# Optimization experiments

Measured on AMD Instinct MI355X. Metric: run time of the kernel, lower is better.

## Reference

```python
"""Hybrid bidirectional encoder layer with parallel head groups (Hymba-style).

One combined input projection feeds two token mixers side by side:
  * differential softmax attention (Diff-Transformer) with partial rotary,
  * chunked spatial-gating MLP (gMLP) with a full 128x128 position-mixing
    matrix per channel group.
Their outputs are concatenated over head groups and passed through one output
projection. This is followed by a gated MLP with a centred depthwise conv
(width 3) before the activation, and a Gemma-3n style per-layer input
embedding add. There is one final RMSNorm.

Inputs:  x (BATCH, SEQ, D_MODEL) f32, p (DEPTH, BATCH, SEQ, 256) f32,
         positions (BATCH, SEQ) int32, plus per-layer stacked parameters.
Output:  (BATCH, SEQ, D_MODEL)
"""
import math
import jax, jax.numpy as jnp
from jax import lax

D_MODEL = 2048
BATCH = 4
SEQ = 2048
DEPTH = 1

D_MIX = D_MODEL
ATTN_WIDTH = D_MIX // 2
GMLP_WIDTH = D_MIX - ATTN_WIDTH
ATTN_HEAD_DIM = 128
N_ATTN_HEADS = ATTN_WIDTH // ATTN_HEAD_DIM
DIFF_HALF = ATTN_HEAD_DIM // 2
ROPE_DIM = DIFF_HALF // 4
ROPE_THETA = 500000.0
N_GMLP_HEADS = 8
GMLP_HEAD_DIM = GMLP_WIDTH // N_GMLP_HEADS
CHUNK = 128
Q_BLOCK = 128
QK_WIDTH = N_ATTN_HEADS * 2 * DIFF_HALF
IN_WIDTH = 2 * QK_WIDTH + ATTN_WIDTH + 2 * GMLP_WIDTH
D_FF = 5632
CONV_WIDTH = 3
PLE_DIM = 256
EPS = 1e-6


def rms_norm(x, g):
    xf = x.astype(jnp.float32)
    y = xf * lax.rsqrt(jnp.mean(xf * xf, axis=-1, keepdims=True) + EPS)
    return (y * g.astype(jnp.float32)).astype(x.dtype)


def layer_norm(x, g, b):
    xf = x.astype(jnp.float32)
    mu = jnp.mean(xf, axis=-1, keepdims=True)
    var = jnp.mean(jnp.square(xf - mu), axis=-1, keepdims=True)
    y = (xf - mu) * lax.rsqrt(var + EPS)
    return (y * g.astype(jnp.float32) + b.astype(jnp.float32)).astype(x.dtype)


def rope_tables(positions, dtype):
    inv_freq = ROPE_THETA ** (-jnp.arange(0, ROPE_DIM, 2, dtype=jnp.float32) / ROPE_DIM)
    ang = positions.astype(jnp.float32)[..., None] * inv_freq
    cos = jnp.cos(ang)[:, :, None, None, :].astype(dtype)
    sin = jnp.sin(ang)[:, :, None, None, :].astype(dtype)
    return cos, sin


def apply_partial_rope(t, cos, sin):
    half = ROPE_DIM // 2
    r1 = t[..., :half]
    r2 = t[..., half:ROPE_DIM]
    rotated = jnp.concatenate([r1 * cos - r2 * sin, r2 * cos + r1 * sin], axis=-1)
    return jnp.concatenate([rotated, t[..., ROPE_DIM:]], axis=-1)


def diff_attention(q, k, v, lam, lambda_init, g_subln):
    B, S = q.shape[0], q.shape[1]
    nb = S // Q_BLOCK
    scale = DIFF_HALF ** -0.5
    qb = q.reshape(B, nb, Q_BLOCK, N_ATTN_HEADS, 2, DIFF_HALF).transpose(1, 0, 2, 3, 4, 5)

    def block(qi):
        s = jnp.einsum('bqhcd,bkhcd->bhcqk', qi, k).astype(jnp.float32) * scale
        pr = jax.nn.softmax(s, axis=-1)
        a = pr[:, :, 0] - lam * pr[:, :, 1]
        return jnp.einsum('bhqk,bkhd->bqhd', a.astype(v.dtype), v)

    o = lax.map(block, qb)
    o = o.transpose(1, 0, 2, 3, 4).reshape(B, S, N_ATTN_HEADS, ATTN_HEAD_DIM)
    o = rms_norm(o, g_subln) * (1.0 - lambda_init)
    return o.reshape(B, S, ATTN_WIDTH)


def spatial_gating(u, v, ln_g, ln_b, w_s, b_s):
    B, S = u.shape[0], u.shape[1]
    u = jax.nn.gelu(u, approximate=False)
    v = layer_norm(jax.nn.gelu(v, approximate=False), ln_g, ln_b)
    vc = v.reshape(B, S // CHUNK, CHUNK, N_GMLP_HEADS, GMLP_HEAD_DIM)
    mixed = jnp.einsum('hpq,bcqhd->bcphd', w_s, vc) + b_s.T[None, None, :, :, None]
    return u * mixed.reshape(B, S, GMLP_WIDTH)


def conv_glu_ffn(x, w_up, conv_w, conv_b, w_down):
    h = x @ w_up
    hp = jnp.pad(h, ((0, 0), (1, 1), (0, 0)))
    h = hp[:, :-2] * conv_w[0] + hp[:, 1:-1] * conv_w[1] + hp[:, 2:] * conv_w[2] + conv_b
    g, u = jnp.split(h, 2, axis=-1)
    return (jax.nn.silu(g) * u) @ w_down


def setup_inputs(seed: int = 0) -> dict:
    key = jax.random.key(seed)
    ks = jax.random.split(key, 24)
    f32 = jnp.float32
    nrm = lambda k, shape, s: jax.random.normal(k, shape, f32) * s
    gain = lambda k, shape: 1.0 + 0.05 * jax.random.normal(k, shape, f32)
    L = DEPTH
    x = jax.random.normal(ks[0], (BATCH, SEQ, D_MODEL), f32)
    p = jax.random.normal(ks[1], (DEPTH, BATCH, SEQ, PLE_DIM), f32)
    positions = jnp.broadcast_to(jnp.arange(SEQ, dtype=jnp.int32), (BATCH, SEQ))
    return {
        "x": x,
        "p": p,
        "positions": positions,
        "g_mix": gain(ks[2], (L, D_MODEL)),
        "w_in": nrm(ks[3], (L, D_MODEL, IN_WIDTH), D_MODEL ** -0.5),
        "lambda_q1": nrm(ks[4], (L, DIFF_HALF), 0.1),
        "lambda_k1": nrm(ks[5], (L, DIFF_HALF), 0.1),
        "lambda_q2": nrm(ks[6], (L, DIFF_HALF), 0.1),
        "lambda_k2": nrm(ks[7], (L, DIFF_HALF), 0.1),
        "g_subln": gain(ks[8], (L, ATTN_HEAD_DIM)),
        "gmlp_ln_g": gain(ks[9], (L, GMLP_WIDTH)),
        "gmlp_ln_b": nrm(ks[10], (L, GMLP_WIDTH), 0.02),
        "w_spatial": nrm(ks[11], (L, N_GMLP_HEADS, CHUNK, CHUNK), CHUNK ** -0.5),
        "b_spatial": gain(ks[12], (L, N_GMLP_HEADS, CHUNK)),
        "w_out": nrm(ks[13], (L, D_MIX, D_MODEL), D_MIX ** -0.5),
        "g_ffn": gain(ks[14], (L, D_MODEL)),
        "w_up": nrm(ks[15], (L, D_MODEL, 2 * D_FF), D_MODEL ** -0.5),
        "conv_w": nrm(ks[16], (L, CONV_WIDTH, 2 * D_FF), CONV_WIDTH ** -0.5),
        "conv_b": nrm(ks[17], (L, 2 * D_FF), 0.02),
        "w_down": nrm(ks[18], (L, D_FF, D_MODEL), D_FF ** -0.5),
        "g_ple": gain(ks[19], (L, D_MODEL)),
        "w_ple_gate": nrm(ks[20], (L, D_MODEL, D_MODEL), D_MODEL ** -0.5),
        "w_ple_up": nrm(ks[21], (L, PLE_DIM, D_MODEL), PLE_DIM ** -0.5),
        "g_final": gain(ks[22], (D_MODEL,)),
    }


def reference(x, p, positions, g_mix, w_in, lambda_q1, lambda_k1, lambda_q2, lambda_k2,
              g_subln, gmlp_ln_g, gmlp_ln_b, w_spatial, b_spatial, w_out, g_ffn,
              w_up, conv_w, conv_b, w_down, g_ple, w_ple_gate, w_ple_up, g_final):
    B, S = x.shape[0], x.shape[1]
    cos, sin = rope_tables(positions, x.dtype)
    h = x
    for i in range(DEPTH):
        a = rms_norm(h, g_mix[i])
        z = a @ w_in[i]
        o0, o1, o2, o3 = QK_WIDTH, 2 * QK_WIDTH, 2 * QK_WIDTH + ATTN_WIDTH, 2 * QK_WIDTH + ATTN_WIDTH + GMLP_WIDTH
        q = z[..., :o0].reshape(B, S, N_ATTN_HEADS, 2, DIFF_HALF)
        k = z[..., o0:o1].reshape(B, S, N_ATTN_HEADS, 2, DIFF_HALF)
        v = z[..., o1:o2].reshape(B, S, N_ATTN_HEADS, ATTN_HEAD_DIM)
        gu = z[..., o2:o3]
        gv = z[..., o3:]
        q = apply_partial_rope(q, cos, sin)
        k = apply_partial_rope(k, cos, sin)
        lambda_init = 0.8 - 0.6 * math.exp(-0.3 * i)
        lam = (jnp.exp(jnp.sum(lambda_q1[i].astype(jnp.float32) * lambda_k1[i].astype(jnp.float32)))
               - jnp.exp(jnp.sum(lambda_q2[i].astype(jnp.float32) * lambda_k2[i].astype(jnp.float32)))
               + lambda_init)
        attn_out = diff_attention(q, k, v, lam, lambda_init, g_subln[i])
        gmlp_out = spatial_gating(gu, gv, gmlp_ln_g[i], gmlp_ln_b[i],
                                  w_spatial[i], b_spatial[i])
        mix = jnp.concatenate([attn_out, gmlp_out], axis=-1)
        h = h + mix @ w_out[i]
        h = h + conv_glu_ffn(rms_norm(h, g_ffn[i]), w_up[i], conv_w[i], conv_b[i], w_down[i])
        gate = jax.nn.sigmoid(rms_norm(h, g_ple[i]) @ w_ple_gate[i])
        h = h + (p[i] @ w_ple_up[i]) * gate
    return rms_norm(h, g_final)
```

## Files before the change

kernel.hip:

```cpp
#include <hip/hip_runtime.h>
#include <cstdio>
#include <cstdint>

#ifndef MK_N_LAUNCHES
#define MK_N_LAUNCHES 1
#endif

#define LAS __attribute__((address_space(3)))
#define GAS __attribute__((address_space(1)))
typedef unsigned short bf16_t;
typedef short bf16x8 __attribute__((ext_vector_type(8)));
typedef short s16x4 __attribute__((ext_vector_type(4)));
typedef float f32x4 __attribute__((ext_vector_type(4)));
typedef float f32x2 __attribute__((ext_vector_type(2)));
typedef float f32x16 __attribute__((ext_vector_type(16)));
typedef unsigned u32x4 __attribute__((ext_vector_type(4)));
typedef unsigned u32x2 __attribute__((ext_vector_type(2)));
typedef __bf16 bf16x2_t __attribute__((ext_vector_type(2)));

constexpr int DM = 2048, NBATCH = 4, SEQ = 2048, MTOK = NBATCH * SEQ;
constexpr int NIN = 5120, PARTW = 1024, DFF = 5632, NUP = 2 * DFF, PLE = 256, NHEAD = 8;
constexpr float EPS = 1e-6f;
constexpr float LOG2E = 1.4426950408889634f;
constexpr float C2 = 0.125f * LOG2E;
constexpr float LAMBDA_INIT = 0.2f;

constexpr size_t MiB = 1u << 20;
constexpr size_t WS_CTL = 0, CTL_ZERO_BYTES = 64 * 1024;
constexpr size_t WS_ROPE = 1 * MiB;
constexpr size_t WS_LNST = 2 * MiB;
constexpr size_t WS_SSQ  = 3 * MiB;
constexpr size_t WS_WPUT = 4 * MiB;
constexpr size_t WS_PB   = 5 * MiB;
constexpr size_t WS_HALO = 9 * MiB;
constexpr size_t WS_WINT = 16 * MiB;
constexpr size_t WS_WOUTT = 36 * MiB;
constexpr size_t WS_WUPT = 44 * MiB;
constexpr size_t WS_WDT  = 88 * MiB;
constexpr size_t WS_WGT  = 110 * MiB;
constexpr size_t WS_A    = 118 * MiB;
constexpr size_t WS_H    = 150 * MiB;
constexpr size_t WS_UPB  = 182 * MiB;
constexpr size_t WS_QKVUG = 214 * MiB;
constexpr size_t PART_ELEMS = (size_t)MTOK * PARTW;
constexpr size_t WS_MIX  = 294 * MiB;
constexpr size_t WS_ACT  = 214 * MiB;
constexpr size_t WS_END  = 326 * MiB;
static_assert(WS_ACT + (size_t)MTOK * DFF * 2 <= WS_END && WS_MIX + (size_t)MTOK * DM * 2 <= WS_END, "ws map");

constexpr int CW_BAR = 1024;
constexpr int CW_PANEL = 8192;
constexpr int CW_QA = 4608, CW_QB = 5120, CW_DONE1 = 192, CW_DONE4 = 256;

constexpr int RING_BYTES = 131072;
constexpr int XLDS_OFF = RING_BYTES;
constexpr int LDS_BYTES = 147456;
constexpr int LDSCTL_OFF = LDS_BYTES - 512;
constexpr int CONV_LDS_PER_WAVE = 64 * 65 * 4;
static_assert(XLDS_OFF + 8192 <= LDSCTL_OFF && 8 * CONV_LDS_PER_WAVE <= LDSCTL_OFF, "lds map");

__device__ __forceinline__ unsigned f2bf(float f) { unsigned u = __builtin_bit_cast(unsigned, f); return (u + 0x7fffu + ((u >> 16) & 1u)) >> 16; }
__device__ __forceinline__ unsigned pk2(float lo, float hi) { f32x2 v = {lo, hi}; bf16x2_t b = __builtin_convertvector(v, bf16x2_t); return __builtin_bit_cast(unsigned, b); }
__device__ __forceinline__ float bf2f(unsigned short b) { return __builtin_bit_cast(float, (unsigned)b << 16); }
__device__ __forceinline__ float wave_sum(float v) {
#pragma unroll
    for (int o = 1; o < 64; o <<= 1) v += __shfl_xor(v, o);
    return v;
}
#define LDS_WAIT() asm volatile("s_waitcnt lgkmcnt(0)" ::: "memory")
#define VM_WAIT() asm volatile("s_waitcnt vmcnt(0)" ::: "memory")

__device__ __forceinline__ int fresh_lane() { int l; asm volatile("v_mbcnt_lo_u32_b32 %0, -1, 0\n\tv_mbcnt_hi_u32_b32 %0, -1, %0" : "=v"(l)); return l; }
namespace pg8 {
constexpr int BM = 256, BK = 64, HALF = 128, HTB = HALF * BK * 2, STAGE_BYTES = 8 * HTB, NXCD = 8, WGM = 8;
__host__ __device__ __forceinline__ int lds_byte(int r, int c) { const int st = (r >> 4) * 2 + (c >> 5), rr = r & 15, cc = c & 31, ob = rr * 64 + cc * 2; return st * 1024 + (ob ^ (((ob >> 9) & 1) << 5)); }
__host__ __device__ __forceinline__ void stage_rc(int b, int& R, int& C) { const int st = b / 1024, sb = b % 1024, swz = sb ^ (((sb >> 9) & 1) << 5); R = (st >> 1) * 16 + swz / 64; C = (st & 1) * 32 + (swz % 64) / 2; }
__host__ __device__ __forceinline__ int perm32(int rho) { const int n = rho >> 4, i = rho & 15; return 8 * (i >> 2) + 4 * n + (i & 3); }

struct Unit { int pm, pn; };
struct Gemm { const bf16_t* A; const bf16_t* Bt; int M, N, K; };

struct StaticOrder {
    int nM, nN, nwg, G, c;
    __host__ __device__ void init(int M, int N, int G_, int c_) { nM = M / BM; nN = N / BM; nwg = nM * nN; G = G_; c = c_; }
    __host__ __device__ bool next(int i, Unit& u) const {
        const long L = (long)i * G + c; if (L >= nwg) return false;
        int wgid = (int)L; { const int q = nwg / NXCD, r = nwg % NXCD, xcd = wgid % NXCD, off = wgid / NXCD; wgid = (xcd < r ? xcd * (q + 1) : r * (q + 1) + (xcd - r) * q) + off; }
        const int nig = WGM * nN, gid = wgid / nig, fm = gid * WGM, gsz = (nM - fm) < WGM ? (nM - fm) : WGM;
        u.pm = fm + ((wgid % nig) % gsz); u.pn = (wgid % nig) / gsz; return true;
    }
    __device__ __forceinline__ void a_ready(const Unit&) const {}
    __device__ __forceinline__ void done(const Unit&) const {}
};

struct SmallOrder {
    int first, stride, count;
    __device__ __forceinline__ bool next(int i, Unit& u) const { if (i >= count) return false; const int v = first + i * stride; u.pm = v >> 3; u.pn = v & 7; return true; }
    __device__ __forceinline__ void a_ready(const Unit&) const {}
    __device__ __forceinline__ void done(const Unit&) const {}
};

__device__ __forceinline__ f32x2 gelu_pk(f32x2 v) {
    const f32x2 av = __builtin_elementwise_abs(v), d = av * 0.2316418882f + 1.0f;
    f32x2 t; t.x = __builtin_amdgcn_rcpf(d.x); t.y = __builtin_amdgcn_rcpf(d.y);
    f32x2 q = t * 0.5307027145f + (-0.7265760135f); q = q * t + 0.7107068705f; q = q * t + (-0.142248368f); q = q * t + 0.127414796f; q = q * t;
    const f32x2 s = (v * v) * (-0.72134752044f);
    f32x2 e; e.x = __builtin_amdgcn_exp2f(s.x); e.y = __builtin_amdgcn_exp2f(s.y);
    const f32x2 m = v * (q * e), r = v - m;
    f32x2 o; o.x = v.x < 0.f ? m.x : r.x; o.y = v.y < 0.f ? m.y : r.y; return o;
}
__device__ __forceinline__ f32x4 gelu4(f32x4 v) { const f32x2 a = gelu_pk((f32x2){v[0], v[1]}), b = gelu_pk((f32x2){v[2], v[3]}); return (f32x4){a.x, a.y, b.x, b.y}; }
__device__ __forceinline__ u32x4 pack8(f32x4 v0, f32x4 v1) { u32x4 w; w.x = pk2(v0[0], v0[1]); w.y = pk2(v0[2], v0[3]); w.z = pk2(v1[0], v1[1]); w.w = pk2(v1[2], v1[3]); return w; }
__device__ __forceinline__ float dot4(f32x4 a) { return (a[0] * a[0] + a[1] * a[1]) + (a[2] * a[2] + a[3] * a[3]); }
__device__ __forceinline__ float sum4(f32x4 a) { return (a[0] + a[1]) + (a[2] + a[3]); }
__device__ __forceinline__ f32x4 shfl_xor4(f32x4 v, int m) { return (f32x4){__shfl_xor(v[0], m), __shfl_xor(v[1], m), __shfl_xor(v[2], m), __shfl_xor(v[3], m)}; }


struct EpiIn {
    static constexpr bool PERM = true, AFTER_DRAIN = false;
    bf16_t* qkvug; const float* rope; float* lnstat;
    __device__ __forceinline__ void operator()(f32x4 (&acc)[2][2][4][2], const Unit& u, int wr, int wc, int fr, int fq) const {
        const int t = u.pn >> 2, colt = (u.pn & 3) * BM;
        bf16_t* base = qkvug + (size_t)t * PART_ELEMS;
        const int row0 = u.pm * BM + wr * 64 + fr, col0 = colt + wc * 32 + 8 * fq;
        if (t <= 1) {
            const float sc = (t == 0) ? C2 : 1.0f;
            const bool rotw = ((wc & 1) == 0);
            const float sgn = (fq == 0) ? -1.0f : 1.0f;
#pragma unroll
            for (int ai = 0; ai < 2; ++ai)
#pragma unroll
                for (int m = 0; m < 4; ++m) {
                    const int row = row0 + ai * HALF + m * 16;
                    f32x4 c0 = {1.f, 1.f, 1.f, 1.f}, c1 = c0, s0 = {0.f, 0.f, 0.f, 0.f}, s1 = s0;
                    if (rotw) { const float* rp = rope + (size_t)row * 16; c0 = *(const f32x4*)(rp); c1 = *(const f32x4*)(rp + 4); s0 = *(const f32x4*)(rp + 8); s1 = *(const f32x4*)(rp + 12); }
#pragma unroll
                    for (int bj = 0; bj < 2; ++bj) {
                        f32x4 v0 = acc[ai][bj][m][0], v1 = acc[ai][bj][m][1];
                        if (rotw) {
                            const f32x4 p0 = shfl_xor4(v0, 16), p1 = shfl_xor4(v1, 16);
                            const f32x4 r0 = v0 * c0 + (p0 * s0) * sgn, r1 = v1 * c1 + (p1 * s1) * sgn;
                            if (fq < 2) { v0 = r0; v1 = r1; }
                        }
                        v0 = v0 * sc; v1 = v1 * sc;
                        *(u32x4*)(base + (size_t)row * PARTW + col0 + bj * HALF) = pack8(v0, v1);
                    }
                }
        } else if (t == 2) {
#pragma unroll
            for (int ai = 0; ai < 2; ++ai)
#pragma unroll
                for (int m = 0; m < 4; ++m) {
                    const int row = row0 + ai * HALF + m * 16;
#pragma unroll
                    for (int bj = 0; bj < 2; ++bj) *(u32x4*)(base + (size_t)row * PARTW + col0 + bj * HALF) = pack8(acc[ai][bj][m][0], acc[ai][bj][m][1]);
                }
        } else {
#pragma unroll
            for (int ai = 0; ai < 2; ++ai)
#pragma unroll
                for (int m = 0; m < 4; ++m) {
                    const int row = row0 + ai * HALF + m * 16;
                    float s = 0.f, q = 0.f;
#pragma unroll
                    for (int bj = 0; bj < 2; ++bj) {
                        const f32x4 v0 = gelu4(acc[ai][bj][m][0]), v1 = gelu4(acc[ai][bj][m][1]);
                        s += sum4(v0) + sum4(v1); q += dot4(v0) + dot4(v1);
                        *(u32x4*)(base + (size_t)row * PARTW + col0 + bj * HALF) = pack8(v0, v1);
                    }
                    if (t == 4) {
                        s += __shfl_xor(s, 16); s += __shfl_xor(s, 32); q += __shfl_xor(q, 16); q += __shfl_xor(q, 32);
                        if (fq == 0) *(f32x2*)(lnstat + ((size_t)row * 16 + (u.pn & 3) * 4 + wc) * 2) = (f32x2){s, q};
                    }
                }
        }
    }
};

struct EpiBf16 {
    static constexpr bool PERM = true, AFTER_DRAIN = false;
    bf16_t* C; int ldc;
    __device__ __forceinline__ void operator()(f32x4 (&acc)[2][2][4][2], const Unit& u, int wr, int wc, int fr, int fq) const {
        const int row0 = u.pm * BM + wr * 64 + fr, col0 = u.pn * BM + wc * 32 + 8 * fq;
#pragma unroll
        for (int ai = 0; ai < 2; ++ai)
#pragma unroll
            for (int m = 0; m < 4; ++m) { bf16_t* rowp = C + (size_t)(row0 + ai * HALF + m * 16) * ldc + col0;
#pragma unroll
                for (int bj = 0; bj < 2; ++bj) *(u32x4*)(rowp + bj * HALF) = pack8(acc[ai][bj][m][0], acc[ai][bj][m][1]); }
    }
};
struct EpiF32 {
    static constexpr bool PERM = true, AFTER_DRAIN = false;
    float* C; int ldc;
    __device__ __forceinline__ void operator()(f32x4 (&acc)[2][2][4][2], const Unit& u, int wr, int wc, int fr, int fq) const {
        const int row0 = u.pm * BM + wr * 64 + fr, col0 = u.pn * BM + wc * 32 + 8 * fq;
#pragma unroll
        for (int ai = 0; ai < 2; ++ai)
#pragma unroll
            for (int m = 0; m < 4; ++m) { float* rowp = C + (size_t)(row0 + ai * HALF + m * 16) * ldc + col0;
#pragma unroll
                for (int bj = 0; bj < 2; ++bj) { *(f32x4*)(rowp + bj * HALF) = acc[ai][bj][m][0]; *(f32x4*)(rowp + bj * HALF + 4) = acc[ai][bj][m][1]; } }
    }
};

__device__ __forceinline__ void unpack8(u32x4 w, f32x4& a, f32x4& b) {
    a = (f32x4){__builtin_bit_cast(float, w.x << 16), __builtin_bit_cast(float, w.x & 0xffff0000u), __builtin_bit_cast(float, w.y << 16), __builtin_bit_cast(float, w.y & 0xffff0000u)};
    b = (f32x4){__builtin_bit_cast(float, w.z << 16), __builtin_bit_cast(float, w.z & 0xffff0000u), __builtin_bit_cast(float, w.w << 16), __builtin_bit_cast(float, w.w & 0xffff0000u)};
}
template <int MODE>
struct EpiResid {
    static constexpr bool PERM = true, AFTER_DRAIN = false;
    const void* base; bf16_t* out; float* ssq; const float* sd0; const float* gmix;
    __device__ __forceinline__ void operator()(f32x4 (&acc)[2][2][4][2], const Unit& u, int wr, int wc, int fr, int fq) const {
        const int row0 = u.pm * BM + wr * 64 + fr, col0 = u.pn * BM + wc * 32 + 8 * fq;
        f32x4 gi[2][2];
        if (MODE == 2) {
#pragma unroll
            for (int bj = 0; bj < 2; ++bj)
#pragma unroll
                for (int n = 0; n < 2; ++n) { const f32x4 gq = *(const f32x4*)(gmix + col0 + bj * HALF + 4 * n);
#pragma unroll
                    for (int j = 0; j < 4; ++j) gi[bj][n][j] = (gq[j] != 0.f) ? __builtin_amdgcn_rcpf(gq[j]) : 0.f; }
        }
#pragma unroll
        for (int ai = 0; ai < 2; ++ai)
#pragma unroll
            for (int m = 0; m < 4; ++m) {
                const int row = row0 + ai * HALF + m * 16; float ss = 0.f;
                float sd = 1.f; if (MODE == 2) sd = sd0[row];
#pragma unroll
                for (int bj = 0; bj < 2; ++bj) {
                    const size_t off = (size_t)row * DM + col0 + bj * HALF;
                    f32x4 b0, b1;
                    if (MODE == 0) { b0 = *(const f32x4*)((const float*)base + off); b1 = *(const f32x4*)((const float*)base + off + 4); }
                    else { unpack8(*(const u32x4*)((const bf16_t*)base + off), b0, b1); if (MODE == 2) { b0 = b0 * sd * gi[bj][0]; b1 = b1 * sd * gi[bj][1]; } }
                    const f32x4 h0 = b0 + acc[ai][bj][m][0], h1 = b1 + acc[ai][bj][m][1];
                    ss += dot4(h0) + dot4(h1);
                    *(u32x4*)(out + off) = pack8(h0, h1);
                }
                ss += __shfl_xor(ss, 16); ss += __shfl_xor(ss, 32);
                if (fq == 0) unsafeAtomicAdd(ssq + row, ss);
            }
    }
};

template <bool FUSED>
struct EpiPle {
    static constexpr bool PERM = true, AFTER_DRAIN = false;
    const bf16_t* h; const bf16_t* upb; float* out; const float* ssq_in; float* ssq; unsigned* cnt; const float* gfin;
    __device__ __forceinline__ void operator()(f32x4 (&acc)[2][2][4][2], const Unit& u, int wr, int wc, int fr, int fq) const {
        const int row0 = u.pm * BM + wr * 64 + fr, col0 = u.pn * BM + wc * 32 + 8 * fq;
#pragma unroll
        for (int ai = 0; ai < 2; ++ai)
#pragma unroll
            for (int m = 0; m < 4; ++m) {
                const int row = row0 + ai * HALF + m * 16; float ss = 0.f;
                const float rs = __builtin_amdgcn_rsqf(ssq_in[row] * (1.0f / DM) + EPS) * (-LOG2E);
#pragma unroll
                for (int bj = 0; bj < 2; ++bj) {
                    const size_t off = (size_t)row * DM + col0 + bj * HALF;
                    f32x4 hb[2], ub[2]; unpack8(*(const u32x4*)(h + off), hb[0], hb[1]); unpack8(*(const u32x4*)(upb + off), ub[0], ub[1]);
#pragma unroll
                    for (int n = 0; n < 2; ++n) {
                        const f32x4 z = acc[ai][bj][m][n] * rs;
                        f32x4 gt;
#pragma unroll
                        for (int j = 0; j < 4; ++j) gt[j] = __builtin_amdgcn_rcpf(1.0f + __builtin_amdgcn_exp2f(z[j]));
                        const f32x4 h3 = hb[n] + ub[n] * gt;
                        if (FUSED) acc[ai][bj][m][n] = h3; else *(f32x4*)(out + off + 4 * n) = h3;
                        ss += dot4(h3);
                    }
                }
                ss += __shfl_xor(ss, 16); ss += __shfl_xor(ss, 32);
                if (fq == 0) unsafeAtomicAdd(ssq + row, ss);
                asm volatile("" ::: "memory");
            }
        if (FUSED) {
            asm volatile("s_waitcnt vmcnt(0)" ::: "memory");
            unsigned* pc = cnt + 64 * u.pm;
            if ((threadIdx.x & 63) == 0) (void)__hip_atomic_fetch_add(pc, 1u, __ATOMIC_RELAXED, __HIP_MEMORY_SCOPE_AGENT);
            { unsigned sp = 0;
              while ((unsigned)__builtin_amdgcn_readfirstlane((int)__hip_atomic_load(pc, __ATOMIC_RELAXED, __HIP_MEMORY_SCOPE_AGENT)) < 64u) { __builtin_amdgcn_s_sleep(2); if (++sp > (1u << 20)) break; } }
            f32x4 gf[2][2];
#pragma unroll
            for (int bj = 0; bj < 2; ++bj)
#pragma unroll
                for (int n = 0; n < 2; ++n) gf[bj][n] = *(const f32x4*)(gfin + col0 + bj * HALF + 4 * n);
#pragma unroll
            for (int ai = 0; ai < 2; ++ai)
#pragma unroll
                for (int m = 0; m < 4; ++m) {
                    const int row = row0 + ai * HALF + m * 16;
                    float tot = 0.f; if (fq == 0) tot = unsafeAtomicAdd(ssq + row, 0.0f);
                    tot = __shfl(tot, fr);
                    const float rn = __builtin_amdgcn_rsqf(tot * (1.0f / DM) + EPS);
#pragma unroll
                    for (int bj = 0; bj < 2; ++bj)
#pragma unroll
                        for (int n = 0; n < 2; ++n) *(f32x4*)(out + (size_t)row * DM + col0 + bj * HALF + 4 * n) = acc[ai][bj][m][n] * rn * gf[bj][n];
                }
        }
    }
};

__device__ __forceinline__ float dpp_ror1(float v) { float r; asm volatile("s_nop 1\n\tv_mov_b32_dpp %0, %1 row_ror:1 row_mask:0xf bank_mask:0xf" : "=v"(r) : "v"(v)); return r; }
__device__ __forceinline__ float dpp_rol1(float v) { float r; asm volatile("s_nop 1\n\tv_mov_b32_dpp %0, %1 row_ror:15 row_mask:0xf bank_mask:0xf" : "=v"(r) : "v"(v)); return r; }
__device__ __forceinline__ f32x4 ror4(f32x4 v) { return (f32x4){dpp_ror1(v[0]), dpp_ror1(v[1]), dpp_ror1(v[2]), dpp_ror1(v[3])}; }
__device__ __forceinline__ f32x4 rol4(f32x4 v) { return (f32x4){dpp_rol1(v[0]), dpp_rol1(v[1]), dpp_rol1(v[2]), dpp_rol1(v[3])}; }
__device__ __forceinline__ void dpp_rot8(f32x4& pv, f32x4& nx, const f32x4& sp, const f32x4& sn) {
    float p0, p1, p2, p3, n0, n1, n2, n3;
    asm volatile("s_nop 1\n\t"
                 "v_mov_b32_dpp %0, %8 row_ror:1 row_mask:0xf bank_mask:0xf\n\t"
                 "v_mov_b32_dpp %1, %9 row_ror:1 row_mask:0xf bank_mask:0xf\n\t"
                 "v_mov_b32_dpp %2, %10 row_ror:1 row_mask:0xf bank_mask:0xf\n\t"
                 "v_mov_b32_dpp %3, %11 row_ror:1 row_mask:0xf bank_mask:0xf\n\t"
                 "v_mov_b32_dpp %4, %12 row_ror:15 row_mask:0xf bank_mask:0xf\n\t"
                 "v_mov_b32_dpp %5, %13 row_ror:15 row_mask:0xf bank_mask:0xf\n\t"
                 "v_mov_b32_dpp %6, %14 row_ror:15 row_mask:0xf bank_mask:0xf\n\t"
                 "v_mov_b32_dpp %7, %15 row_ror:15 row_mask:0xf bank_mask:0xf"
                 : "=&v"(p0), "=&v"(p1), "=&v"(p2), "=&v"(p3), "=&v"(n0), "=&v"(n1), "=&v"(n2), "=&v"(n3)
                 : "v"(sp[0]), "v"(sp[1]), "v"(sp[2]), "v"(sp[3]), "v"(sn[0]), "v"(sn[1]), "v"(sn[2]), "v"(sn[3]));
    pv = (f32x4){p0, p1, p2, p3}; nx = (f32x4){n0, n1, n2, n3};
}
__device__ __forceinline__ f32x4 fma4(f32x4 a, f32x4 b, f32x4 c) { return (f32x4){__builtin_fmaf(a[0], b[0], c[0]), __builtin_fmaf(a[1], b[1], c[1]), __builtin_fmaf(a[2], b[2], c[2]), __builtin_fmaf(a[3], b[3], c[3])}; }
struct EpiConvGlu {
    static constexpr bool PERM = true, AFTER_DRAIN = false;
    bf16_t* act; float* halo; const float* ssq_in; const float* cw; const float* cb; LAS unsigned char* xl;
    __device__ __forceinline__ void operator()(f32x4 (&acc)[2][2][4][2], const Unit& u, int wr, int wc, int fr, int fq) const {
        const int row0 = u.pm * BM + wr * 64 + fr, cc0 = wc * 32 + 8 * fq;
#pragma unroll
        for (int ai = 0; ai < 2; ++ai)
#pragma unroll
            for (int m = 0; m < 4; ++m) {
                const float rs = __builtin_amdgcn_rsqf(ssq_in[row0 + ai * HALF + m * 16] * (1.0f / DM) + EPS);
#pragma unroll
                for (int bj = 0; bj < 2; ++bj)
#pragma unroll
                    for (int n = 0; n < 2; ++n) acc[ai][bj][m][n] = acc[ai][bj][m][n] * rs;
            }
#ifndef NO_CONV2
        LAS float* XF = (LAS float*)xl;
        LAS float* XL = (LAS float*)(xl + 4096);
#pragma unroll
        for (int ai = 0; ai < 2; ++ai) {
            const int run = ai * 2 + wr;
#pragma unroll
            for (int bj = 0; bj < 2; ++bj)
#pragma unroll
                for (int n = 0; n < 2; ++n) {
                    const int col = bj * HALF + cc0 + 4 * n;
                    if (fr == 0) *(LAS f32x4*)(XF + run * 256 + col) = acc[ai][bj][0][n];
                    if (fr == 15) *(LAS f32x4*)(XL + run * 256 + col) = acc[ai][bj][3][n];
                }
        }
        {
            float* hb = halo + (size_t)u.pm * 4 * NUP + (size_t)u.pn * BM;
            if (wr == 0 && fr < 2) {
#pragma unroll
                for (int bj = 0; bj < 2; ++bj)
#pragma unroll
                    for (int n = 0; n < 2; ++n) *(f32x4*)(hb + (size_t)fr * NUP + bj * HALF + cc0 + 4 * n) = acc[0][bj][0][n];
            }
            if (wr == 1 && fr >= 14) {
#pragma unroll
                for (int bj = 0; bj < 2; ++bj)
#pragma unroll
                    for (int n = 0; n < 2; ++n) *(f32x4*)(hb + (size_t)(fr - 12) * NUP + bj * HALF + cc0 + 4 * n) = acc[1][bj][3][n];
            }
        }
        asm volatile("s_waitcnt lgkmcnt(0)" ::: "memory"); __builtin_amdgcn_s_barrier(); asm volatile("" ::: "memory");
#else
        LAS float* XF = (LAS float*)xl; LAS float* XL = (LAS float*)(xl + 4096);
#endif
#ifndef NO_CONV3
        const int chbase = u.pn * HALF + cc0;
#pragma unroll
        for (int bj = 0; bj < 2; ++bj) {
#pragma unroll
            for (int n = 0; n < 2; ++n) {
                const int ch = bj * DFF + chbase + 4 * n, col = bj * HALF + cc0 + 4 * n;
                const f32x4 w0 = *(const f32x4*)(cw + ch), w1 = *(const f32x4*)(cw + NUP + ch), w2 = *(const f32x4*)(cw + 2 * NUP + ch), bb = *(const f32x4*)(cb + ch);
#pragma unroll
                for (int ai = 0; ai < 2; ++ai) {
                    const int run = ai * 2 + wr;
                    f32x4 hp = {0.f, 0.f, 0.f, 0.f}, hn = {0.f, 0.f, 0.f, 0.f};
                    if (run > 0) hp = *(const LAS f32x4*)(XL + (run - 1) * 256 + col);
                    if (run < 3) hn = *(const LAS f32x4*)(XF + (run + 1) * 256 + col);
                    f32x4 pv[4], nx[4];
#pragma unroll
                    for (int m = 0; m < 4; ++m) {
                        const f32x4 old = acc[ai][bj][m][n];
                        const f32x4 below = (m > 0) ? acc[ai][bj][m > 0 ? m - 1 : 0][n] : hp;
                        const f32x4 above = (m < 3) ? acc[ai][bj][m < 3 ? m + 1 : 3][n] : hn;
                        dpp_rot8(pv[m], nx[m], (fr == 15) ? below : old, (fr == 0) ? above : old);
                    }
#pragma unroll
                    for (int m = 0; m < 4; ++m) acc[ai][bj][m][n] = fma4(w2, nx[m], fma4(w1, acc[ai][bj][m][n], fma4(w0, pv[m], bb)));
                    asm volatile("" : "+v"(acc[ai][bj][0][n]), "+v"(acc[ai][bj][1][n]), "+v"(acc[ai][bj][2][n]), "+v"(acc[ai][bj][3][n]));
                    __builtin_amdgcn_sched_barrier(0);
                }
            }
        }
#else
        const int chbase = u.pn * HALF + cc0;
#endif
#pragma unroll
        for (int ai = 0; ai < 2; ++ai)
#pragma unroll
            for (int m = 0; m < 4; ++m) {
                const int row = row0 + ai * HALF + m * 16;
                f32x4 o[2];
#pragma unroll
                for (int n = 0; n < 2; ++n) { const f32x4 gq = acc[ai][0][m][n], uq = acc[ai][1][m][n];
#pragma unroll
                    for (int j = 0; j < 4; ++j) o[n][j] = gq[j] * __builtin_amdgcn_rcpf(1.0f + __builtin_amdgcn_exp2f(gq[j] * (-LOG2E))) * uq[j]; }
                *(u32x4*)(act + (size_t)row * DFF + chbase) = pack8(o[0], o[1]);
            }
    }
};

template <class Epi, class Sched, bool ALIGN_EPI = false, bool SP2 = false>
__device__ __forceinline__ void gemm_phase(LAS unsigned char* lds, const Gemm g, const Sched& S, const Epi& E, int tid_bias = 0) {
    const int wid = __builtin_amdgcn_readfirstlane((int)(threadIdx.x >> 6)) + tid_bias, lane = fresh_lane(), tid = wid * 64 + lane, wr = wid >> 2, wc = wid & 3, fr = lane & 15, fq = lane >> 4;
    const int K = g.K, nt = K / BK;
    unsigned voffA[2], voffB[2];
#pragma unroll
    for (int i = 0; i < 2; ++i) { int R, C; stage_rc(tid * 16 + i * 8192, R, C); const int Rb = Epi::PERM ? ((R & ~31) + perm32(R & 31)) : R;
        voffA[i] = (unsigned)(R * K + C) * 2u; voffB[i] = (unsigned)(Rb * K + C) * 2u; }
    const size_t kstep = (size_t)(BK * 2);
    const size_t hstep = (size_t)HALF * K * 2;
    const size_t tstep = 2 * hstep;
    const unsigned ldsw = (unsigned)wid * 1024u;
    const int aoff = lds_byte(wr * 64 + fr, fq * 8), boff = lds_byte(wc * 32 + fr, fq * 8);
#define PG8_SA(b, h) (((b) * 2 + (h)) * HTB)
#define PG8_SB(b, h) ((4 + (b) * 2 + (h)) * HTB)
#define PG8_STAGE(bufoff, gbase, voff) do { _Pragma("unroll") for (int _i = 0; _i < 2; ++_i) \
        __builtin_amdgcn_global_load_lds((const unsigned*)((const char*)(gbase) + (voff)[_i]), (LAS unsigned*)(lds + (bufoff) + ldsw + _i * 8192), 16, 0, 0); } while (0)
#define PG8_LDA(dst, b, h) do { _Pragma("unroll") for (int m = 0; m < 4; ++m) _Pragma("unroll") for (int k = 0; k < 2; ++k) dst[m][k] = *(const LAS bf16x8*)(lds + PG8_SA(b, h) + aoff + m * 2048 + k * 1024); } while (0)
#define PG8_LDB(dst, b, h) do { _Pragma("unroll") for (int n = 0; n < 2; ++n) _Pragma("unroll") for (int k = 0; k < 2; ++k) dst[n][k] = *(const LAS bf16x8*)(lds + PG8_SB(b, h) + boff + n * 2048 + k * 1024); } while (0)
#define PG8_MMA(ai, bj, At, Bt) do { __builtin_amdgcn_s_setprio(1); _Pragma("unroll") for (int m = 0; m < 4; ++m) _Pragma("unroll") for (int n = 0; n < 2; ++n) _Pragma("unroll") for (int k = 0; k < 2; ++k) \
        acc[ai][bj][m][n] = __builtin_amdgcn_mfma_f32_16x16x32_bf16(Bt[n][k], At[m][k], acc[ai][bj][m][n], 0, 0, 0); __builtin_amdgcn_s_setprio(0); } while (0)
#define PG8_WAIT_V(n) asm volatile("s_waitcnt vmcnt(" #n ")" ::: "memory")
#define PG8_WAIT_L(n) asm volatile("s_waitcnt lgkmcnt(" #n ")" ::: "memory")
#define PG8_BAR __builtin_amdgcn_s_barrier()
#define PG8_SCHED __builtin_amdgcn_sched_barrier(0)
    Unit cur, nxt; int ui = 0;
    if (!S.next(0, cur)) return;
    f32x4 acc[2][2][4][2];
#pragma unroll
    for (int a = 0; a < 2; ++a)
#pragma unroll
        for (int b = 0; b < 2; ++b)
#pragma unroll
            for (int m = 0; m < 4; ++m)
#pragma unroll
                for (int n = 0; n < 2; ++n) acc[a][b][m][n] = (f32x4){0.f, 0.f, 0.f, 0.f};
    bf16x8 At[4][2], B0[2][2], B1[2][2];
    const char* cA = (const char*)g.A + (size_t)cur.pm * tstep; const char* cB = (const char*)g.Bt + (size_t)cur.pn * tstep;
    S.a_ready(cur);
    if constexpr (SP2) {
        PG8_STAGE(PG8_SB(0, 0), cB, voffB); PG8_STAGE(PG8_SB(0, 1), cB + hstep, voffB); PG8_STAGE(PG8_SA(0, 0), cA, voffA); PG8_STAGE(PG8_SA(0, 1), cA + hstep, voffA);
        if (wr == 1) PG8_BAR;
        PG8_WAIT_V(2); PG8_BAR;
        PG8_STAGE(PG8_SB(1, 0), cB + kstep, voffB); PG8_STAGE(PG8_SA(1, 0), cA + kstep, voffA); PG8_STAGE(PG8_SB(1, 1), cB + hstep + kstep, voffB);
        PG8_WAIT_V(6); PG8_BAR;
    } else {
        PG8_STAGE(PG8_SB(0, 0), cB, voffB); PG8_STAGE(PG8_SA(0, 0), cA, voffA); PG8_STAGE(PG8_SB(0, 1), cB + hstep, voffB); PG8_STAGE(PG8_SA(0, 1), cA + hstep, voffA);
        if (wr == 1) PG8_BAR;
        PG8_WAIT_V(4); PG8_BAR;
        PG8_STAGE(PG8_SB(1, 0), cB + kstep, voffB); PG8_STAGE(PG8_SA(1, 0), cA + kstep, voffA); PG8_STAGE(PG8_SB(1, 1), cB + hstep + kstep, voffB);
        PG8_WAIT_V(6); PG8_BAR;
    }
    for (;;) {
        const bool has_next = S.next(ui + 1, nxt);
        const char* nA = has_next ? (const char*)g.A + (size_t)nxt.pm * tstep : cA; const char* nB = has_next ? (const char*)g.Bt + (size_t)nxt.pn * tstep : cB;
        for (int t = 0; t < nt; t += 2) {
            const bool last = (t == nt - 2);
            const char* a1 = cA + (size_t)(t + 1) * kstep;
            const char* a2 = last ? nA : cA + (size_t)(t + 2) * kstep; const char* b2 = last ? nB : cB + (size_t)(t + 2) * kstep;
            const char* a3 = a2 + kstep; const char* b3 = b2 + kstep;
            if (last && has_next) S.a_ready(nxt);
            if constexpr (SP2) {
            PG8_LDB(B0, 0, 0); PG8_LDB(B1, 0, 1); PG8_SCHED; PG8_LDA(At, 0, 0); PG8_STAGE(PG8_SA(1, 1), a1 + hstep, voffA);
            PG8_WAIT_V(8); PG8_WAIT_L(0); PG8_BAR; PG8_MMA(0, 0, At, B0); PG8_MMA(0, 1, At, B1); PG8_BAR; PG8_SCHED;
            PG8_LDA(At, 0, 1); PG8_STAGE(PG8_SB(0, 0), b2, voffB); PG8_STAGE(PG8_SB(0, 1), b2 + hstep, voffB); PG8_STAGE(PG8_SA(0, 0), a2, voffA);
            PG8_WAIT_V(8); PG8_WAIT_L(0); PG8_BAR; PG8_MMA(1, 0, At, B0); PG8_MMA(1, 1, At, B1); PG8_BAR; PG8_SCHED;
            PG8_LDB(B0, 1, 0); PG8_LDB(B1, 1, 1); PG8_SCHED; PG8_LDA(At, 1, 0); PG8_STAGE(PG8_SA(0, 1), a2 + hstep, voffA);
            PG8_WAIT_V(8); PG8_WAIT_L(0); PG8_BAR; PG8_MMA(0, 0, At, B0); PG8_MMA(0, 1, At, B1); PG8_BAR; PG8_SCHED;
            PG8_LDA(At, 1, 1); PG8_STAGE(PG8_SB(1, 0), b3, voffB); PG8_STAGE(PG8_SB(1, 1), b3 + hstep, voffB); PG8_STAGE(PG8_SA(1, 0), a3, voffA);
            PG8_WAIT_V(8); PG8_WAIT_L(0); PG8_BAR; PG8_MMA(1, 0, At, B0); PG8_MMA(1, 1, At, B1); PG8_BAR; PG8_SCHED;
            } else {
            PG8_LDB(B0, 0, 0); PG8_SCHED; PG8_LDA(At, 0, 0); PG8_STAGE(PG8_SA(1, 1), a1 + hstep, voffA);
            PG8_WAIT_L(8); PG8_BAR; PG8_WAIT_L(0); PG8_MMA(0, 0, At, B0); PG8_BAR; PG8_SCHED;
            PG8_LDB(B1, 0, 1); PG8_STAGE(PG8_SB(0, 0), b2, voffB);
            PG8_BAR; PG8_WAIT_L(0); PG8_MMA(0, 1, At, B1); PG8_BAR;
            PG8_LDA(At, 0, 1); PG8_STAGE(PG8_SA(0, 0), a2, voffA);
            PG8_BAR; PG8_WAIT_L(0); PG8_MMA(1, 0, At, B0); PG8_BAR; PG8_SCHED;
            PG8_STAGE(PG8_SB(0, 1), b2 + hstep, voffB);
            PG8_WAIT_V(6); PG8_BAR; PG8_MMA(1, 1, At, B1); PG8_BAR;
            PG8_LDB(B0, 1, 0); PG8_SCHED; PG8_LDA(At, 1, 0); PG8_STAGE(PG8_SA(0, 1), a2 + hstep, voffA);
            PG8_WAIT_L(8); PG8_BAR; PG8_WAIT_L(0); PG8_MMA(0, 0, At, B0); PG8_BAR; PG8_SCHED;
            PG8_LDB(B1, 1, 1); PG8_STAGE(PG8_SB(1, 0), b3, voffB);
            PG8_BAR; PG8_WAIT_L(0); PG8_MMA(0, 1, At, B1); PG8_BAR;
            PG8_LDA(At, 1, 1); PG8_STAGE(PG8_SA(1, 0), a3, voffA);
            PG8_BAR; PG8_WAIT_L(0); PG8_MMA(1, 0, At, B0); PG8_BAR; PG8_SCHED;
            PG8_STAGE(PG8_SB(1, 1), b3 + hstep, voffB);
            PG8_WAIT_V(6); PG8_BAR; PG8_MMA(1, 1, At, B1); PG8_BAR;
            }
        }
        if constexpr (ALIGN_EPI) { if (wr == 0) PG8_BAR; }
        if constexpr (!Epi::AFTER_DRAIN) { const int l2 = fresh_lane(); E(acc, cur, wr, wc, l2 & 15, l2 >> 4); S.done(cur); }
        if (!has_next) break;
#pragma unroll
        for (int a = 0; a < 2; ++a)
#pragma unroll
            for (int b = 0; b < 2; ++b)
#pragma unroll
                for (int m = 0; m < 4; ++m)
#pragma unroll
                    for (int n = 0; n < 2; ++n) acc[a][b][m][n] = (f32x4){0.f, 0.f, 0.f, 0.f};
        cur = nxt; cA = nA; cB = nB; ++ui;
        if constexpr (ALIGN_EPI) { if (wr == 1) PG8_BAR; }
    }
    PG8_WAIT_V(0);
    if constexpr (!ALIGN_EPI) { if (wr == 0) PG8_BAR; }
    PG8_BAR;
#undef PG8_SA
#undef PG8_SB
#undef PG8_STAGE
#undef PG8_LDA
#undef PG8_LDB
#undef PG8_MMA
#undef PG8_WAIT_V
#undef PG8_WAIT_L
#undef PG8_BAR
#undef PG8_SCHED
}
}

#define XB_TMO      128
#define XB_XCNT(j)  (256  + 64 * (j))
#define XB_XSUB(j)  (1280 + 64 * (j))
#define XB_XGEN(j)  (2304 + 64 * (j))
#define XB_TOP      3328
#define XB_TOPGEN   3392
#define XCD_BAR_WORDS 3456
#define XB_SPIN_CAP (1u << 18)
__device__ __forceinline__ unsigned xb_ld(unsigned* p)              { return __hip_atomic_load(p, __ATOMIC_RELAXED, __HIP_MEMORY_SCOPE_AGENT); }
__device__ __forceinline__ unsigned xb_add(unsigned* p, unsigned v) { return __hip_atomic_fetch_add(p, v, __ATOMIC_RELAXED, __HIP_MEMORY_SCOPE_AGENT); }
__device__ __forceinline__ unsigned xb_xcc_id() { return (unsigned)__builtin_amdgcn_s_getreg((3 << 11) | 20) & 0xFu; }
#define XB_SPIN(cond, bar) do { unsigned _sp = 0; while (cond) { __builtin_amdgcn_s_sleep(1); \
    if ((++_sp & 255u) == 0u) { if (xb_ld(&(bar)[XB_TMO])) break; if (_sp > XB_SPIN_CAP) { atomicAdd(&(bar)[XB_TMO], 1u); break; } } } } while (0)
struct XcdBarrier { unsigned* bar; unsigned x; volatile LAS unsigned* st; };
__device__ __forceinline__ XcdBarrier xcd_barrier_post(unsigned* bar, volatile LAS unsigned* st) {
    XcdBarrier b; b.bar = bar; b.x = xb_xcc_id(); b.st = st;
    if (threadIdx.x == 0) (void)xb_add(&bar[XB_XCNT(b.x)], 1u);
    return b;
}
__device__ __forceinline__ void xcd_barrier_complete(unsigned* bar, unsigned x, unsigned& nloc, unsigned& nx) {
    const unsigned G = gridDim.x * gridDim.y * gridDim.z;
    unsigned sum, cnt, mine, sp = 0u;
    for (;;) {
        sum = 0u; cnt = 0u; mine = 0u;
#pragma unroll
        for (unsigned j = 0; j < 16; ++j) { const unsigned c = xb_ld(&bar[XB_XCNT(j)]); sum += c; cnt += (c > 0u) ? 1u : 0u; mine = (j == x) ? c : mine; }
        if (sum == G) break;
        __builtin_amdgcn_s_sleep(1);
        if ((++sp & 255u) == 0u) { if (xb_ld(&bar[XB_TMO])) break; if (sp > XB_SPIN_CAP) { atomicAdd(&bar[XB_TMO], 1u); break; } }
    }
    nloc = mine > 0u ? mine : 1u; nx = cnt > 0u ? cnt : 1u;
}
__device__ __forceinline__ void xcd_barrier(const XcdBarrier& b) {
    asm volatile("s_waitcnt vmcnt(0)" ::: "memory");
    __syncthreads();
    if (threadIdx.x == 0) {
        unsigned* bar = b.bar;
        __builtin_amdgcn_s_waitcnt(0);
        unsigned nloc = b.st[0], nx = b.st[1];
        if (nloc == 0u) { xcd_barrier_complete(bar, b.x, nloc, nx); b.st[0] = nloc; b.st[1] = nx; }
        const unsigned old = xb_add(&bar[XB_XSUB(b.x)], 1u);
        const unsigned gen = old / nloc;
        if (old + 1u == (gen + 1u) * nloc) {
            __builtin_amdgcn_fence(__ATOMIC_RELEASE, "agent");
            asm volatile("s_waitcnt vmcnt(0)" ::: "memory");
            const unsigned og = xb_add(&bar[XB_TOP], 1u);
            const unsigned tg = og / nx;
            if (og + 1u == (tg + 1u) * nx) xb_add(&bar[XB_TOPGEN], 1u);
            else XB_SPIN(xb_ld(&bar[XB_TOPGEN]) == tg, bar);
            __builtin_amdgcn_fence(__ATOMIC_ACQUIRE, "agent");
            xb_add(&bar[XB_XGEN(b.x)], 1u);
            asm volatile("s_waitcnt vmcnt(0)" ::: "memory");
        } else {
            XB_SPIN(xb_ld(&bar[XB_XGEN(b.x)]) == gen, bar);
            __builtin_amdgcn_fence(__ATOMIC_ACQUIRE, "agent");
            asm volatile("s_waitcnt vmcnt(0)" ::: "memory");
        }
    }
    __syncthreads();
}

struct Frame {
    LAS unsigned char* lds;
    int tid, lane, wave, vcu, G;
    const float *x, *p; const int* pos;
    const float *g_mix, *w_in, *lq1, *lk1, *lq2, *lk2, *g_subln, *ln_g, *ln_b, *w_sp, *b_sp, *w_out, *g_ffn, *w_up, *conv_w, *conv_b, *w_down, *g_ple, *w_gate, *w_pup, *g_final;
    float* out; unsigned char* ws;
};

__device__ __forceinline__ void conv_load(const float* W, int N, int item, int lane, f32x4 (&v)[16]) {
    const int nblk = N / 64, kb = item / nblk, nb = item % nblk, k0 = 64 * kb, n0 = 64 * nb;
    const int lr = lane >> 4, lc = (lane & 15) * 4;
    const float* src = W + (size_t)(k0 + lr) * N + n0 + lc;
#pragma unroll
    for (int i = 0; i < 16; ++i) v[i] = __builtin_nontemporal_load((const f32x4*)(src + (size_t)(4 * i) * N));
}
template <int MODE>
__device__ __forceinline__ void conv_store(f32x4 (&v)[16], int K, int N, bf16_t* WT, LAS float* scr, int item, int lane, const float* gk = nullptr) {
    const int nblk = N / 64, kb = item / nblk, nb = item % nblk, k0 = 64 * kb, n0 = 64 * nb;
    const int lr = lane >> 4, lc = (lane & 15) * 4;
#pragma unroll
    for (int i = 0; i < 16; ++i) { if (gk) v[i] = v[i] * gk[k0 + 4 * i + lr];
        LAS float* d = scr + (4 * i + lr) * 65 + lc; d[0] = v[i][0]; d[1] = v[i][1]; d[2] = v[i][2]; d[3] = v[i][3]; }
    LDS_WAIT(); asm volatile("" ::: "memory");
    int r0 = n0;
    if (MODE == 1) { const int isu = n0 >= DFF ? 1 : 0, ch = n0 - isu * DFF; r0 = (ch >> 7) * 256 + isu * 128 + (ch & 127); }
    const int c = lane & 7;
#pragma unroll
    for (int j = 0; j < 8; ++j) { const int n = (lane >> 3) + 8 * j; const LAS float* sp = scr + (8 * c) * 65 + n;
        u32x4 o; o.x = pk2(sp[0], sp[65]); o.y = pk2(sp[2 * 65], sp[3 * 65]); o.z = pk2(sp[4 * 65], sp[5 * 65]); o.w = pk2(sp[6 * 65], sp[7 * 65]);
        *(u32x4*)(WT + (size_t)(r0 + n) * K + k0 + 8 * c) = o; }
    LDS_WAIT(); asm volatile("" ::: "memory");
}
template <int MODE>
__device__ __forceinline__ void conv_item(const float* W, int K, int N, bf16_t* WT, LAS float* scr, int item, int lane, const float* gk = nullptr) {
    f32x4 v[16]; conv_load(W, N, item, lane, v); conv_store<MODE>(v, K, N, WT, scr, item, lane, gk);
}
template <int MODE>
__device__ __forceinline__ void conv_pair(const float* W, int K, int N, bf16_t* WT, LAS float* scr, int item, int lane, const float* gk = nullptr) {
    f32x4 va[16], vb[16]; conv_load(W, N, item, lane, va); conv_load(W, N, item + 1, lane, vb);
    conv_store<MODE>(va, K, N, WT, scr, item, lane, gk); conv_store<MODE>(vb, K, N, WT, scr, item + 1, lane, gk);
}
constexpr int IT_OUT = (DM / 64) * (DM / 64), IT_UP = (DM / 64) * (NUP / 64), IT_DN = (DFF / 64) * (DM / 64), IT_G = IT_OUT;
constexpr int SEG_A_ITEMS = IT_OUT + IT_UP, SEG_B_ITEMS = IT_DN + IT_G;
__device__ __forceinline__ unsigned q_ld(unsigned* p) { return __hip_atomic_load(p, __ATOMIC_RELAXED, __HIP_MEMORY_SCOPE_AGENT); }
__device__ __forceinline__ unsigned q_add(unsigned* p, unsigned v) { return __hip_atomic_fetch_add(p, v, __ATOMIC_RELAXED, __HIP_MEMORY_SCOPE_AGENT); }
__device__ __forceinline__ void conv_drain(Frame& F, int seg, unsigned done_target) {
    LAS float* scr = (LAS float*)(F.lds + F.wave * CONV_LDS_PER_WAVE);
    unsigned char* ws = F.ws; unsigned* ctl = (unsigned*)(ws + WS_CTL);
    unsigned* q = ctl + (seg ? CW_QB : CW_QA); unsigned* dn = ctl + (seg ? CW_DONE4 : CW_DONE1);
    const int nit = seg ? SEG_B_ITEMS : SEG_A_ITEMS, per = nit / 8;
    const int home = (int)(blockIdx.x & 7);
    for (int ss = 0; ss < 8; ++ss) {
        const int sh = (home + ss) & 7; unsigned* qh = q + 64 * sh;
        for (;;) {
            if (done_target) { if ((unsigned)__builtin_amdgcn_readfirstlane((int)q_ld(dn)) >= done_target) return; }
            if ((int)__builtin_amdgcn_readfirstlane((int)q_ld(qh)) >= per) break;
            unsigned i0 = 0; if (F.lane == 0) i0 = q_add(qh, 2u);
            i0 = (unsigned)__builtin_amdgcn_readfirstlane((int)i0);
            if ((int)i0 >= per) break;
            { const int it = sh * per + (int)i0;
                if (seg == 0) { if (it < IT_OUT) conv_pair<0>(F.w_out, DM, DM, (bf16_t*)(ws + WS_WOUTT), scr, it, F.lane); else conv_pair<1>(F.w_up, DM, NUP, (bf16_t*)(ws + WS_WUPT), scr, it - IT_OUT, F.lane, F.g_ffn); }
                else { if (it < IT_DN) conv_pair<0>(F.w_down, DFF, DM, (bf16_t*)(ws + WS_WDT), scr, it, F.lane); else conv_pair<0>(F.w_gate, DM, DM, (bf16_t*)(ws + WS_WGT), scr, it - IT_DN, F.lane, F.g_ple); } }
        }
    }
}
static_assert(SEG_A_ITEMS % 16 == 0 && SEG_B_ITEMS % 16 == 0 && IT_OUT % 2 == 0 && IT_DN % 2 == 0, "queue shards / item pairs");
__device__ __forceinline__ void p0_prologue(Frame& F) {
    LAS float* scr = (LAS float*)(F.lds + F.wave * CONV_LDS_PER_WAVE);
    const int gw = F.vcu * 8 + F.wave, NGW = F.G * 8;
    unsigned char* ws = F.ws;
    constexpr int I_IN = (DM / 64) * (NIN / 64), I_PU = (PLE / 64) * (DM / 64);
    for (int it = gw; it < I_IN + I_PU; it += 2 * NGW) {
        const int it2 = it + NGW; const bool two = it2 < I_IN + I_PU;
        f32x4 va[16], vb[16];
        if (it < I_IN) conv_load(F.w_in, NIN, it, F.lane, va); else conv_load(F.w_pup, DM, it - I_IN, F.lane, va);
        if (two) { if (it2 < I_IN) conv_load(F.w_in, NIN, it2, F.lane, vb); else conv_load(F.w_pup, DM, it2 - I_IN, F.lane, vb); }
        if (it < I_IN) conv_store<0>(va, DM, NIN, (bf16_t*)(ws + WS_WINT), scr, it, F.lane); else conv_store<0>(va, PLE, DM, (bf16_t*)(ws + WS_WPUT), scr, it - I_IN, F.lane);
        if (two) { if (it2 < I_IN) conv_store<0>(vb, DM, NIN, (bf16_t*)(ws + WS_WINT), scr, it2, F.lane); else conv_store<0>(vb, PLE, DM, (bf16_t*)(ws + WS_WPUT), scr, it2 - I_IN, F.lane); }
    }
    bf16_t* A0 = (bf16_t*)(ws + WS_A);
    {
        f32x4 v[8], nv[8];
        int m = gw;
        if (m < MTOK) { const f32x4* xr = (const f32x4*)(F.x + (size_t)m * DM) + F.lane;
#pragma unroll
            for (int j = 0; j < 8; ++j) nv[j] = __builtin_nontemporal_load(xr + 64 * j); }
        for (; m < MTOK; m += NGW) {
#pragma unroll
            for (int j = 0; j < 8; ++j) v[j] = nv[j];
            if (m + NGW < MTOK) { const f32x4* xr = (const f32x4*)(F.x + (size_t)(m + NGW) * DM) + F.lane;
#pragma unroll
                for (int j = 0; j < 8; ++j) nv[j] = __builtin_nontemporal_load(xr + 64 * j); }
            float s = 0.f;
#pragma unroll
            for (int j = 0; j < 8; ++j) s += pg8::dot4(v[j]);
            const float sd = sqrtf(wave_sum(s) * (1.0f / DM) + EPS), rstd = 1.0f / sd;
            if (F.lane == 0) ((float*)(ws + WS_SSQ))[3 * MTOK + m] = sd;
            u32x2* o8 = (u32x2*)(A0 + (size_t)m * DM) + F.lane;
#pragma unroll
            for (int j = 0; j < 8; ++j) { const f32x4 gq = *((const f32x4*)F.g_mix + F.lane + 64 * j); const f32x4 y = v[j] * rstd * gq; u32x2 w; w.x = pk2(y[0], y[1]); w.y = pk2(y[2], y[3]); o8[64 * j] = w; }
        }
    }
    {
        const int gt = F.vcu * 512 + F.tid, NGT = F.G * 512;
        bf16_t* PB = (bf16_t*)(ws + WS_PB);
        for (int i = gt; i < MTOK * PLE / 4; i += NGT) { const f32x4 v = __builtin_nontemporal_load((const f32x4*)F.p + i); u32x2 w; w.x = pk2(v[0], v[1]); w.y = pk2(v[2], v[3]); *((u32x2*)PB + i) = w; }
        float* rope = (float*)(ws + WS_ROPE);
        for (int i = gt; i < MTOK * 8; i += NGT) {
            const int row = i >> 3, fi = i & 7;
            const float invf = (float)exp2(-(double)fi * (18.931568569324174 / 8.0));
            const float ang = (float)F.pos[row] * invf;
            const double a = (double)ang, kq = rint(a * 0.63661977236758134);
            const double r = fma(-kq, 1.5707963267948966, a) - kq * 6.123233995736766e-17;
            const double r2 = r * r;
            const double sn = r + r * r2 * (-1.0 / 6 + r2 * (1.0 / 120 + r2 * (-1.0 / 5040 + r2 * (1.0 / 362880 + r2 * (-1.0 / 39916800)))));
            const double cs = 1.0 + r2 * (-0.5 + r2 * (1.0 / 24 + r2 * (-1.0 / 720 + r2 * (1.0 / 40320 + r2 * (-1.0 / 3628800 + r2 * (1.0 / 479001600))))));
            const int qd = ((int)kq) & 3;
            const double sv = (qd == 0) ? sn : (qd == 1) ? cs : (qd == 2) ? -sn : -cs;
            const double cv = (qd == 0) ? cs : (qd == 1) ? -sn : (qd == 2) ? -cs : sn;
            rope[(size_t)row * 16 + fi] = (float)cv; rope[(size_t)row * 16 + 8 + fi] = (float)sv;
        }
        float* ssq = (float*)(ws + WS_SSQ);
        for (int i = gt; i < 3 * MTOK; i += NGT) ssq[i] = 0.f;
    }
}

__device__ __forceinline__ int crow(int r, int hi) { return (r & 3) + 8 * (r >> 2) + 4 * hi; }
__device__ __forceinline__ s16x4 vtr(const LAS unsigned char* p) { typedef short v4i16_t __attribute__((ext_vector_type(4))); return __builtin_bit_cast(s16x4, __builtin_amdgcn_ds_read_tr16_b64_v4i16((LAS v4i16_t*)p)); }
#define MF32(a, b, c) __builtin_amdgcn_mfma_f32_32x32x16_bf16((a), (b), (c), 0, 0, 0)
__device__ __forceinline__ void glds16(const void* gsrc, unsigned lds_dst) { unsigned keep;
    asm volatile("s_mov_b32 %0, m0\n\ts_mov_b32 m0, %2\n\ts_nop 0\n\tglobal_load_lds_dwordx4 %1, off\n\ts_mov_b32 m0, %0" : "=&s"(keep) : "v"(gsrc), "s"(lds_dst) : "memory"); }
constexpr float ATT_THR = 8.0f;
__device__ __forceinline__ float rowmax32(const f32x16& a, const f32x16& b) {
    float x = fmaxf(fmaxf(a[0], a[1]), a[2]), y = fmaxf(fmaxf(b[0], b[1]), b[2]);
#pragma unroll
    for (int r = 3; r < 15; r += 2) { x = fmaxf(fmaxf(x, a[r]), a[r + 1]); y = fmaxf(fmaxf(y, b[r]), b[r + 1]); }
    x = fmaxf(fmaxf(x, a[15]), fmaxf(y, b[15]));
    return fmaxf(x, __shfl_xor(x, 32));
}
__device__ __forceinline__ void att_qk(f32x16& n0, f32x16& n1, const LAS unsigned char* kb, const bf16x8 (&qr)[4]) {
    n0 = (f32x16){}; n1 = (f32x16){};
#pragma unroll
    for (int d0 = 0; d0 < 4; ++d0) {
        const bf16x8 a0 = *(const LAS bf16x8*)(kb + d0 * 2048), a1 = *(const LAS bf16x8*)(kb + d0 * 2048 + 512);
        n0 = MF32(a0, qr[d0], n0); n1 = MF32(a1, qr[d0], n1); }
}
__device__ __forceinline__ float fadd_s(float a, float b) { float r; asm("v_add_f32_e32 %0, %1, %2" : "=v"(r) : "v"(a), "v"(b)); return r; }
__device__ __forceinline__ float fmax3_s(float a, float b, float c) { float r; asm("v_max3_f32 %0, %1, %2, %3" : "=v"(r) : "v"(a), "v"(b), "v"(c)); return r; }
__device__ __forceinline__ float fmax_s(float a, float b) { float r; asm("v_max_f32_e32 %0, %1, %2" : "=v"(r) : "v"(a), "v"(b)); return r; }
#define ATT_SBAR() __builtin_amdgcn_sched_barrier(0)
#ifndef ATT_VPF
#define ATT_VPF 3
#endif
__device__ __forceinline__ u32x4 att_pack8(const f32x16& x, int b) { return (u32x4){pk2(x[b], x[b + 1]), pk2(x[b + 2], x[b + 3]), pk2(x[b + 4], x[b + 5]), pk2(x[b + 6], x[b + 7])}; }
template <bool TRACK, bool HAS_CUR, bool HAS_NEXT>
__device__ __forceinline__ void att_step(f32x16 (&o)[4], f32x16& e0, f32x16& e1, f32x16& c0, f32x16& c1, float& m, float& l, f32x16& negm,
                                         const bf16x8 (&qr)[4], const LAS unsigned char* kb_next, const LAS unsigned char* vb_prev, LAS float* wsf, int r32, int hi) {
    float mx0 = (TRACK && HAS_CUR) ? c0[0] : 0.f, mx1 = (TRACK && HAS_CUR) ? c1[0] : 0.f, s0 = e0[0], s1 = e1[0];
    {
        constexpr int VPF = TRACK ? 2 : ATT_VPF, NB = VPF + 1;
        s16x4 flo[NB], fhi[NB]; u32x4 pw;
#define ATT_VRD(i, slot) do { flo[slot] = vtr(vb_prev + ((((i) & 3) * 4) + ((i) >> 2)) * 1024); fhi[slot] = vtr(vb_prev + ((((i) & 3) * 4) + ((i) >> 2)) * 1024 + 512); } while (0)
#pragma unroll
        for (int i = 0; i < VPF; ++i) ATT_VRD(i, i);
#pragma unroll
        for (int i = 0; i < 16; ++i) {
            if (i + VPF < 16) ATT_VRD(i + VPF, (i + VPF) % NB);
            if ((i & 3) == 0) { const int ks = i >> 2; pw = (ks < 2) ? att_pack8(e0, 8 * (ks & 1)) : att_pack8(e1, 8 * (ks & 1)); }
            const bf16x8 vf = (bf16x8){flo[i % NB][0], flo[i % NB][1], flo[i % NB][2], flo[i % NB][3], fhi[i % NB][0], fhi[i % NB][1], fhi[i % NB][2], fhi[i % NB][3]};
            o[i & 3] = MF32(__builtin_bit_cast(bf16x8, pw), vf, o[i & 3]);
            if (TRACK && i > 0) { s0 = fadd_s(s0, e0[i]); s1 = fadd_s(s1, e1[i]); }
            if (TRACK && HAS_CUR && i > 0) { if (i & 1) mx0 = fmax3_s(mx0, c0[i], c1[i]); else mx1 = fmax3_s(mx1, c0[i], c1[i]); }
            ATT_SBAR();
        }
#undef ATT_VRD
    }
    if (!TRACK) {
#pragma unroll
        for (int i = 1; i < 16; ++i) { s0 = fadd_s(s0, e0[i]); s1 = fadd_s(s1, e1[i]); }
    }
    l += s0 + s1;
    if (HAS_CUR) {
        float rm = fmaxf(mx0, mx1); if (TRACK) rm = fmaxf(rm, __shfl_xor(rm, 32));
        if (TRACK && __any(rm > ATT_THR)) {
            const float dl = fmaxf(rm, 0.f), alpha = __builtin_amdgcn_exp2f(-dl); m += dl; l *= alpha;
#pragma unroll
            for (int r = 0; r < 16; ++r) { c0[r] -= dl; c1[r] -= dl; negm[r] = -m; }
            if (hi == 0) wsf[r32] = alpha;
            LDS_WAIT();
#pragma unroll
            for (int r = 0; r < 16; ++r) { const float ar = wsf[crow(r, hi)];
#pragma unroll
                for (int d = 0; d < 4; ++d) o[d][r] *= ar; }
        }
        ATT_SBAR();
        if (HAS_NEXT) {
            bf16x8 ka[2], kc[2];
            ka[0] = *(const LAS bf16x8*)(kb_next); kc[0] = *(const LAS bf16x8*)(kb_next + 512);
#pragma unroll
            for (int d0 = 0; d0 < 4; ++d0) {
                if (d0 < 3) { ka[(d0 + 1) & 1] = *(const LAS bf16x8*)(kb_next + (d0 + 1) * 2048); kc[(d0 + 1) & 1] = *(const LAS bf16x8*)(kb_next + (d0 + 1) * 2048 + 512); }
                if (d0 == 0) e0 = MF32(ka[0], qr[0], negm); else e0 = MF32(ka[d0 & 1], qr[d0], e0);
#pragma unroll
                for (int r = 4 * d0; r < 4 * d0 + 4; ++r) c0[r] = __builtin_amdgcn_exp2f(c0[r]);
                ATT_SBAR();
                if (d0 == 0) e1 = MF32(kc[0], qr[0], negm); else e1 = MF32(kc[d0 & 1], qr[d0], e1);
#pragma unroll
                for (int r = 4 * d0; r < 4 * d0 + 4; ++r) c1[r] = __builtin_amdgcn_exp2f(c1[r]);
                ATT_SBAR();
            }
        } else {
#pragma unroll
            for (int r = 0; r < 16; ++r) { c0[r] = __builtin_amdgcn_exp2f(c0[r]); c1[r] = __builtin_amdgcn_exp2f(c1[r]); }
        }
        asm volatile("" : "+v"(c0), "+v"(c1));
        ATT_SBAR();
    }
}
__device__ __forceinline__ void att_qk_c(f32x16& n0, f32x16& n1, const LAS unsigned char* kb, const bf16x8 (&qr)[4], const f32x16& negm) {
#pragma unroll
    for (int d0 = 0; d0 < 4; ++d0) {
        const bf16x8 a0 = *(const LAS bf16x8*)(kb + d0 * 2048), a1 = *(const LAS bf16x8*)(kb + d0 * 2048 + 512);
        if (d0 == 0) { n0 = MF32(a0, qr[0], negm); n1 = MF32(a1, qr[0], negm); } else { n0 = MF32(a0, qr[d0], n0); n1 = MF32(a1, qr[d0], n1); } }
}
constexpr float ATT_HEADROOM = 64.0f;
#ifndef ATT_FAST_TRACK
#define ATT_FAST_TRACK false
#endif
template <bool TRACK>
__device__ __forceinline__ bool attn_unit(int b, int h, int qb, const bf16_t* Qg, const bf16_t* Kg, const bf16_t* Vg, bf16_t* MIX, const float* g_subln, float lam, LAS unsigned char* lds) {
    const int tid = threadIdx.x, lane = tid & 63, r32 = lane & 31, hi = lane >> 5;
    const int wid = __builtin_amdgcn_readfirstlane(tid >> 6), c = wid >> 2, wq = wid & 3;
    const size_t rowbase = (size_t)b * SEQ; const int q0 = qb * 128 + wq * 32;
    constexpr int NT = SEQ / 64;
    bf16x8 qr[4];
    { const bf16_t* qp = Qg + (rowbase + q0 + r32) * PARTW + h * 128 + c * 64 + hi * 8;
#pragma unroll
      for (int d0 = 0; d0 < 4; ++d0) qr[d0] = *(const bf16x8*)(qp + d0 * 16); }
    const bf16_t* ksrc = Kg + (rowbase + lane) * PARTW + h * 128;
    const bf16_t* vsrc = Vg + (rowbase + (lane >> 2)) * PARTW + h * 128 + (lane & 3) * 8;
    const unsigned lds0 = (unsigned)(uintptr_t)lds;
#define AT_KSLOT(s) ((s) * 16384)
#define AT_VSLOT(s) (49152 + (s) * 16384)
#define AT_DMA_K(t, s) do { _Pragma("unroll") for (int _i = 0; _i < 2; ++_i) { const int kc = wid + 8 * _i; \
        glds16(ksrc + (size_t)(t) * 64 * PARTW + kc * 8, (unsigned)__builtin_amdgcn_readfirstlane((int)(lds0 + AT_KSLOT(s) + kc * 1024))); } } while (0)
#define AT_DMA_V(t, s) do { _Pragma("unroll") for (int _i = 0; _i < 2; ++_i) { const int pi = wid + 8 * _i, d0v = pi >> 2, kg = pi & 3; \
        glds16(vsrc + ((size_t)(t) * 64 + kg * 16) * PARTW + d0v * 32, (unsigned)__builtin_amdgcn_readfirstlane((int)(lds0 + AT_VSLOT(s) + pi * 1024))); } } while (0)
#define AT_WAITBAR() do { asm volatile("s_waitcnt vmcnt(0) lgkmcnt(0)" ::: "memory"); __builtin_amdgcn_s_barrier(); asm volatile("" ::: "memory"); } while (0)
    f32x16 o[4];
#pragma unroll
    for (int i = 0; i < 4; ++i) o[i] = (f32x16){};
    float mrow, lsum = 0.f;
    LAS float* wsf = (LAS float*)(lds + 98304) + wid * 64;
    const int koff = (c * 8 + hi) * 1024 + r32 * 16;
    const int voff = ((lane >> 4) & 1) * 32 + (lane & 3) * 8 + (4 * hi + ((lane & 15) >> 2)) * 64;
    f32x16 pA0, pA1, pB0, pB1;
    LAS unsigned* redo = (LAS unsigned*)(lds + LDSCTL_OFF + 320);
    if (!TRACK) { if (tid == 0) *redo = 0u; }
    AT_DMA_K(0, 0); AT_DMA_V(0, 0); AT_DMA_K(1, 1);
    AT_WAITBAR();
    AT_DMA_K(2, 2); AT_DMA_V(1, 1);
    f32x16 negm = (f32x16){};
    att_qk_c(pA0, pA1, lds + AT_KSLOT(0) + koff, qr, negm);
    mrow = rowmax32(pA0, pA1); if (!TRACK) mrow += ATT_HEADROOM;
#pragma unroll
    for (int r = 0; r < 16; ++r) negm[r] = -mrow;
    att_qk_c(pB0, pB1, lds + AT_KSLOT(1) + koff, qr, negm);
#pragma unroll
    for (int r = 0; r < 16; ++r) { pA0[r] = __builtin_amdgcn_exp2f(pA0[r] - mrow); pA1[r] = __builtin_amdgcn_exp2f(pA1[r] - mrow); }
    int sk = 2, sv = 0;
#define AT_TOP(t) do { AT_WAITBAR(); const int sk2 = (sk == 2) ? 0 : sk + 1;   \
        if ((t) + 2 < NT) AT_DMA_K((t) + 2, sk2); if ((t) + 1 < NT) AT_DMA_V((t) + 1, sk); } while (0)
#define AT_ADV() do { sk = (sk == 2) ? 0 : sk + 1; sv = (sv == 2) ? 0 : sv + 1; } while (0)
    for (int t = 1; t + 1 < NT; t += 2) {
        AT_TOP(t);
        att_step<TRACK, true, true>(o, pA0, pA1, pB0, pB1, mrow, lsum, negm, qr, lds + AT_KSLOT(sk) + koff, lds + AT_VSLOT(sv) + voff, wsf, r32, hi);
        AT_ADV();
        AT_TOP(t + 1);
        att_step<TRACK, true, true>(o, pB0, pB1, pA0, pA1, mrow, lsum, negm, qr, lds + AT_KSLOT(sk) + koff, lds + AT_VSLOT(sv) + voff, wsf, r32, hi);
        AT_ADV();
    }
    AT_TOP(NT - 1);
    att_step<TRACK, true, false>(o, pA0, pA1, pB0, pB1, mrow, lsum, negm, qr, lds + AT_KSLOT(sk) + koff, lds + AT_VSLOT(sv) + voff, wsf, r32, hi);
    AT_ADV();
    att_step<TRACK, false, false>(o, pB0, pB1, pA0, pA1, mrow, lsum, negm, qr, lds + AT_KSLOT(sk) + koff, lds + AT_VSLOT(sv) + voff, wsf, r32, hi);
    if (!TRACK) { if (__any(!(lsum < 0x1p100f))) { if ((lane & 63) == 0) *redo = 1u; } }
    LDS_WAIT(); __builtin_amdgcn_s_barrier(); asm volatile("" ::: "memory");
    if (!TRACK) { if (__builtin_amdgcn_readfirstlane((int)*redo) != 0) { __builtin_amdgcn_s_barrier(); return false; } }
    float lt = lsum + __shfl_xor(lsum, 32);
    float inv = 1.0f / lt; if (c == 1) inv *= lam;
    if (hi == 0) wsf[r32] = inv;
    LDS_WAIT();
#pragma unroll
    for (int r = 0; r < 16; ++r) { const float ar = wsf[crow(r, hi)];
#pragma unroll
        for (int d = 0; d < 4; ++d) o[d][r] *= ar; }
    LAS float* X = (LAS float*)lds + wq * 4096;
    if (c == 1) {
#pragma unroll
        for (int d = 0; d < 4; ++d)
#pragma unroll
            for (int r = 0; r < 16; ++r) X[(d * 16 + r) * 64 + lane] = o[d][r];
    }
    LDS_WAIT(); __builtin_amdgcn_s_barrier(); asm volatile("" ::: "memory");
    if (c == 0) {
        float gs[4];
#pragma unroll
        for (int d = 0; d < 4; ++d) gs[d] = g_subln[32 * d + r32] * (1.0f - LAMBDA_INIT);
        LAS bf16_t* stg = (LAS bf16_t*)(lds + 65536 + wq * 8192);
#pragma unroll
        for (int r = 0; r < 16; ++r) {
            float ss = 0.f;
#pragma unroll
            for (int d = 0; d < 4; ++d) { o[d][r] -= X[(d * 16 + r) * 64 + lane]; ss += o[d][r] * o[d][r]; }
            ss += __shfl_xor(ss, 1); ss += __shfl_xor(ss, 2); ss += __shfl_xor(ss, 4); ss += __shfl_xor(ss, 8); ss += __shfl_xor(ss, 16);
            const float rn = __builtin_amdgcn_rsqf(ss * (1.0f / 128.0f) + EPS);
#pragma unroll
            for (int d = 0; d < 4; ++d) stg[crow(r, hi) * 128 + 32 * d + r32] = (bf16_t)f2bf(o[d][r] * rn * gs[d]);
        }
        LDS_WAIT();
        bf16_t* ob = MIX + (rowbase + qb * 128 + wq * 32) * DM + h * 128;
#pragma unroll
        for (int i = 0; i < 8; ++i) { const int row = i * 4 + (lane >> 4), ch = lane & 15; *(u32x4*)(ob + (size_t)row * DM + ch * 8) = *(const LAS u32x4*)(stg + row * 128 + ch * 8); }
    }
    LDS_WAIT(); __builtin_amdgcn_s_barrier(); asm volatile("" ::: "memory");
#undef AT_DMA_K
#undef AT_DMA_V
#undef AT_TOP
#undef AT_ADV
#undef AT_WAITBAR
    return true;
}

__device__ __forceinline__ void gmlp_unit(int ck, int hh, const bf16_t* Ug, const bf16_t* Gg, const float* lnstat, const float* ln_g, const float* ln_b, const float* w_sp, const float* b_sp, bf16_t* MIX, LAS unsigned char* lds) {
    const int tid = threadIdx.x, lane = tid & 63; const int wid = __builtin_amdgcn_readfirstlane(tid >> 6);
    constexpr int LDW = 136;
    LAS bf16_t* Ws = (LAS bf16_t*)lds;
    LAS bf16_t* VT = (LAS bf16_t*)(lds + 128 * LDW * 2);
    const size_t row0 = (size_t)ck * 128;
    { const float* wp = w_sp + (size_t)hh * 128 * 128;
#pragma unroll
      for (int i = 0; i < 8; ++i) { const int e = (tid + 512 * i) * 4, pr = e >> 7, qc = e & 127; const f32x4 v = *(const f32x4*)(wp + e);
          u32x2 w; w.x = pk2(v[0], v[1]); w.y = pk2(v[2], v[3]); *(LAS u32x2*)(Ws + pr * LDW + qc) = w; } }
    { const int q = tid & 127, dg = tid >> 7;
      const float* st = lnstat + (row0 + q) * 32; float s = 0.f, sq = 0.f;
#pragma unroll
      for (int i = 0; i < 8; ++i) { const f32x4 t4 = *(const f32x4*)(st + 4 * i); s += t4[0] + t4[2]; sq += t4[1] + t4[3]; }
      const float mean = s * (1.0f / 1024.0f), var = fmaxf(sq * (1.0f / 1024.0f) - mean * mean, 0.f), rstd = 1.0f / sqrtf(var + EPS);
      const bf16_t* gp = Gg + (row0 + q) * PARTW + hh * 128 + dg * 32;
      const float* lg = ln_g + hh * 128 + dg * 32; const float* lb = ln_b + hh * 128 + dg * 32;
#pragma unroll
      for (int i = 0; i < 4; ++i) { const bf16x8 gv = *(const bf16x8*)(gp + 8 * i);
          const f32x4 g0 = *(const f32x4*)(lg + 8 * i), g1 = *(const f32x4*)(lg + 8 * i + 4), b0 = *(const f32x4*)(lb + 8 * i), b1 = *(const f32x4*)(lb + 8 * i + 4);
#pragma unroll
          for (int j = 0; j < 8; ++j) { const int d = dg * 32 + 8 * i + j; const float gg = j < 4 ? g0[j & 3] : g1[j & 3], bbv = j < 4 ? b0[j & 3] : b1[j & 3];
              const float vn = (bf2f((unsigned short)gv[j]) - mean) * rstd * gg + bbv;
              VT[d * LDW + q] = (bf16_t)f2bf(vn); } } }
    LDS_WAIT(); __builtin_amdgcn_s_barrier(); asm volatile("" ::: "memory");
    f32x4 acc[8];
#pragma unroll
    for (int n = 0; n < 8; ++n) acc[n] = (f32x4){0.f, 0.f, 0.f, 0.f};
    const int fr = lane & 15, fq = lane >> 4;
#pragma unroll
    for (int ks = 0; ks < 4; ++ks) {
        const bf16x8 a = *(const LAS bf16x8*)(Ws + (16 * wid + fr) * LDW + 32 * ks + 8 * fq);
#pragma unroll
        for (int n = 0; n < 8; ++n) { const bf16x8 bb = *(const LAS bf16x8*)(VT + (16 * n + fr) * LDW + 32 * ks + 8 * fq);
            acc[n] = __builtin_amdgcn_mfma_f32_16x16x32_bf16(bb, a, acc[n], 0, 0, 0); }
    }
    { const int pr = 16 * wid + fr; const float bs = b_sp[hh * 128 + pr];
      const bf16_t* up = Ug + (row0 + pr) * PARTW + hh * 128 + 4 * fq; bf16_t* op = MIX + (row0 + pr) * DM + 1024 + hh * 128 + 4 * fq;
      u32x2 uv[8];
#pragma unroll
      for (int n = 0; n < 8; ++n) uv[n] = *(const u32x2*)(up + 16 * n);
#pragma unroll
      for (int n = 0; n < 8; ++n) { u32x2 w;
          w.x = pk2(__builtin_bit_cast(float, uv[n].x << 16) * (acc[n][0] + bs), __builtin_bit_cast(float, uv[n].x & 0xffff0000u) * (acc[n][1] + bs));
          w.y = pk2(__builtin_bit_cast(float, uv[n].y << 16) * (acc[n][2] + bs), __builtin_bit_cast(float, uv[n].y & 0xffff0000u) * (acc[n][3] + bs));
          *(u32x2*)(op + 16 * n) = w; } }
    LDS_WAIT(); __builtin_amdgcn_s_barrier(); asm volatile("" ::: "memory");
}

struct Args { const void* in[24]; float* out; unsigned char* ws; int ph_lo, ph_hi; };
constexpr int N_PHASES = 8;
__global__ void __launch_bounds__(512, 2) mk_fwd(Args args) {
    extern __shared__ __attribute__((aligned(16))) unsigned char lds_raw[];
    Frame F;
    F.lds = (LAS unsigned char*)lds_raw;
    F.tid = threadIdx.x; F.lane = F.tid & 63; F.wave = __builtin_amdgcn_readfirstlane(F.tid >> 6);
    F.G = gridDim.x; { const int bx = blockIdx.x; F.vcu = (F.G % 8 == 0) ? (bx % 8) * (F.G / 8) + bx / 8 : bx; }
    F.x = (const float*)args.in[0]; F.p = (const float*)args.in[1]; F.pos = (const int*)args.in[2]; F.g_mix = (const float*)args.in[3]; F.w_in = (const float*)args.in[4];
    F.lq1 = (const float*)args.in[5]; F.lk1 = (const float*)args.in[6]; F.lq2 = (const float*)args.in[7]; F.lk2 = (const float*)args.in[8]; F.g_subln = (const float*)args.in[9];
    F.ln_g = (const float*)args.in[10]; F.ln_b = (const float*)args.in[11]; F.w_sp = (const float*)args.in[12]; F.b_sp = (const float*)args.in[13]; F.w_out = (const float*)args.in[14];
    F.g_ffn = (const float*)args.in[15]; F.w_up = (const float*)args.in[16]; F.conv_w = (const float*)args.in[17]; F.conv_b = (const float*)args.in[18]; F.w_down = (const float*)args.in[19];
    F.g_ple = (const float*)args.in[20]; F.w_gate = (const float*)args.in[21]; F.w_pup = (const float*)args.in[22]; F.g_final = (const float*)args.in[23];
    F.out = args.out; F.ws = args.ws;
    unsigned char* ws = args.ws;
    for (int u = F.tid; u < 512 / 4; u += 512) ((LAS unsigned*)(F.lds + LDSCTL_OFF))[u] = 0u;
    __syncthreads();
    const int lo = args.ph_lo, hi = args.ph_hi;
    XcdBarrier bar; bar.bar = (unsigned*)(ws + WS_CTL) + CW_BAR; bar.x = 0; bar.st = nullptr;
    if (hi - lo > 1) bar = xcd_barrier_post((unsigned*)(ws + WS_CTL) + CW_BAR, (volatile LAS unsigned*)(F.lds + LDSCTL_OFF) + 8);
#ifndef PH_MASK
#define PH_MASK 0x1ff
#endif
#define IN(k) (((PH_MASK >> (k)) & 1) && lo <= (k) && (k) < hi)
#define SEAM(k) do { if (IN(k) && IN((k) + 1)) xcd_barrier(bar); } while (0)

    bf16_t* A = (bf16_t*)(ws + WS_A); bf16_t* HB1 = (bf16_t*)(ws + WS_A); bf16_t* HB2 = (bf16_t*)(ws + WS_H); float* SSQ = (float*)(ws + WS_SSQ);
    bf16_t* QKVUG = (bf16_t*)(ws + WS_QKVUG); bf16_t* MIX = (bf16_t*)(ws + WS_MIX); bf16_t* ACT = (bf16_t*)(ws + WS_ACT);
    float* HALO = (float*)(ws + WS_HALO);

    if (IN(0)) { p0_prologue(F); }
    SEAM(0);
    if (IN(1)) {
        { pg8::Gemm g{A, (const bf16_t*)(ws + WS_WINT), MTOK, NIN, DM}; pg8::StaticOrder S; S.init(MTOK, NIN, F.G, (int)blockIdx.x);
          pg8::EpiIn E{QKVUG, (const float*)(ws + WS_ROPE), (float*)(ws + WS_LNST)};
          pg8::gemm_phase<pg8::EpiIn, pg8::StaticOrder, true, true>(F.lds, g, S, E); }
        if (F.G == 256) {
            if (blockIdx.x < 128) { if (F.tid == 0) (void)q_add((unsigned*)(ws + WS_CTL) + CW_DONE1, 1u); } else conv_drain(F, 0, 128u);
        }
    }
    SEAM(1);
    if (IN(2)) {
        const float s1 = wave_sum(F.lq1[F.lane] * F.lk1[F.lane]), s2 = wave_sum(F.lq2[F.lane] * F.lk2[F.lane]);
        const float lam = expf(s1) - expf(s2) + LAMBDA_INIT;
        for (int u = F.vcu; u < NBATCH * NHEAD * 16; u += F.G) { const int bh = u >> 4, qb = u & 15;
            if (!attn_unit<ATT_FAST_TRACK>(bh >> 3, bh & 7, qb, QKVUG, QKVUG + PART_ELEMS, QKVUG + 2 * PART_ELEMS, MIX, F.g_subln, lam, F.lds))
                (void)attn_unit<true>(bh >> 3, bh & 7, qb, QKVUG, QKVUG + PART_ELEMS, QKVUG + 2 * PART_ELEMS, MIX, F.g_subln, lam, F.lds); }
        for (int u = F.vcu; u < 64 * 8; u += F.G) { const int ck = u >> 3, hh = u & 7;
            gmlp_unit(ck, hh, QKVUG + 3 * PART_ELEMS, QKVUG + 4 * PART_ELEMS, (const float*)(ws + WS_LNST), F.ln_g, F.ln_b, F.w_sp, F.b_sp, MIX, F.lds); }
        conv_drain(F, 0, 0u);
    }
    SEAM(2);
    if (IN(3)) {
        pg8::Gemm g{MIX, (const bf16_t*)(ws + WS_WOUTT), MTOK, DM, DM}; pg8::StaticOrder S; S.init(MTOK, DM, F.G, (int)blockIdx.x);
        pg8::EpiResid<2> E{HB1, HB1, SSQ, SSQ + 3 * MTOK, F.g_mix};
        pg8::gemm_phase<pg8::EpiResid<2>, pg8::StaticOrder, true, true>(F.lds, g, S, E);
    }
    SEAM(3);
    if (IN(4)) {
        pg8::Gemm g{HB1, (const bf16_t*)(ws + WS_WUPT), MTOK, NUP, DM}; pg8::StaticOrder S; S.init(MTOK, NUP, F.G, (int)blockIdx.x);
        pg8::EpiConvGlu E{ACT, HALO, SSQ, F.conv_w, F.conv_b, F.lds + XLDS_OFF};
        pg8::gemm_phase<pg8::EpiConvGlu, pg8::StaticOrder, true, true>(F.lds, g, S, E);
        {
            const bool split = (F.G == 256), is_long = split && blockIdx.x < 128;
            pg8::SmallOrder S2;
            if (split) { S2.first = 2 * ((int)blockIdx.x - 128); S2.stride = 1; S2.count = is_long ? 0 : 2; }
            else { S2.first = (int)blockIdx.x; S2.stride = F.G; S2.count = ((int)blockIdx.x < 256) ? (256 - (int)blockIdx.x + F.G - 1) / F.G : 0; }
            int zero = 0; asm volatile("" : "+s"(zero));
            S2.first += zero;
            pg8::Gemm g2{(const bf16_t*)(ws + WS_PB), (const bf16_t*)(ws + WS_WPUT), MTOK, DM, PLE};
            pg8::EpiBf16 E2{(bf16_t*)(ws + WS_UPB), DM};
            pg8::gemm_phase<pg8::EpiBf16, pg8::SmallOrder, false, true>(F.lds, g2, S2, E2, zero);
            if (split) { if (is_long) { if (F.tid == 0) (void)q_add((unsigned*)(ws + WS_CTL) + CW_DONE4, 1u); } else conv_drain(F, 1, 128u); }
        }
    }
    SEAM(4);
    if (IN(5)) {
        const int gt = F.vcu * 512 + F.tid, NGT = F.G * 512;
        constexpr int NB = MTOK / 256 - 1;
        for (int i = gt; i < NB * 2 * DFF; i += NGT) {
            const int ch = i % DFF, w = (i / DFF) & 1, bnd = i / (2 * DFF) + 1;
            if ((bnd & 7) == 0) continue;
            const int pn = ch >> 7, cc = ch & 127; const size_t gi = (size_t)pn * 256 + cc, ui = gi + 128;
            const float* hA = HALO + (size_t)(bnd - 1) * 4 * NUP; const float* hB = HALO + (size_t)bnd * 4 * NUP;
            const float* rp = (w == 0) ? hA + 2 * NUP : hA + 3 * NUP;
            const float* rc = (w == 0) ? hA + 3 * NUP : hB;
            const float* rn = (w == 0) ? hB : hB + NUP;
            const float gq = F.conv_w[ch] * rp[gi] + F.conv_w[NUP + ch] * rc[gi] + F.conv_w[2 * NUP + ch] * rn[gi] + F.conv_b[ch];
            const float uq = F.conv_w[DFF + ch] * rp[ui] + F.conv_w[NUP + DFF + ch] * rc[ui] + F.conv_w[2 * NUP + DFF + ch] * rn[ui] + F.conv_b[DFF + ch];
            const size_t row = (size_t)bnd * 256 - 1 + w;
            ACT[row * DFF + ch] = (bf16_t)f2bf(gq * __builtin_amdgcn_rcpf(1.0f + __builtin_amdgcn_exp2f(gq * (-LOG2E))) * uq);
        }
        conv_drain(F, 1, 0u);
    }
    SEAM(5);
    if (IN(6)) {
        pg8::Gemm g{ACT, (const bf16_t*)(ws + WS_WDT), MTOK, DM, DFF}; pg8::StaticOrder S; S.init(MTOK, DM, F.G, (int)blockIdx.x);
        pg8::EpiResid<1> E{HB1, HB2, SSQ + MTOK, nullptr, nullptr};
        pg8::gemm_phase<pg8::EpiResid<1>, pg8::StaticOrder, true, true>(F.lds, g, S, E);
    }
    SEAM(6);
    if (IN(7)) {
        bf16_t* UPB = (bf16_t*)(ws + WS_UPB);
        int zero = 0; asm volatile("" : "+s"(zero));
        pg8::Gemm g{HB2, (const bf16_t*)(ws + WS_WGT), MTOK, DM, DM}; pg8::StaticOrder S; S.init(MTOK, DM, F.G, (int)blockIdx.x + zero);
        pg8::EpiPle<true> E{HB2, UPB, F.out, SSQ + MTOK, SSQ + 2 * MTOK, (unsigned*)(ws + WS_CTL) + CW_PANEL, F.g_final};
        pg8::gemm_phase<pg8::EpiPle<true>, pg8::StaticOrder, true, true>(F.lds, g, S, E, zero);
    }
#undef IN
#undef SEAM
}

extern "C" void kernel_launch(void* const* d_in, const int* in_sizes, int n_in, void* d_out, int out_size, void* d_ws, size_t ws_size, hipStream_t stream) {
    static int grid = 0;
    if (grid == 0) {
        if (n_in != 24 || in_sizes[0] != MTOK * DM || out_size != MTOK * DM || ws_size < WS_END) {
            fprintf(stderr, "kernel_launch: unexpected shapes: n_in %d in0 %d out %d ws %zu (need %zu)\n", n_in, n_in > 0 ? in_sizes[0] : -1, out_size, ws_size, (size_t)WS_END); grid = -1; return; }
        int dev = 0, cus = 0, per_cu = 0;
        if (hipGetDevice(&dev) != hipSuccess || hipDeviceGetAttribute(&cus, hipDeviceAttributeMultiprocessorCount, dev) != hipSuccess) { grid = -1; return; }
        if (hipFuncSetAttribute((const void*)mk_fwd, hipFuncAttributeMaxDynamicSharedMemorySize, LDS_BYTES) != hipSuccess) { fprintf(stderr, "kernel_launch: hipFuncSetAttribute failed\n"); grid = -1; return; }
        if (hipOccupancyMaxActiveBlocksPerMultiprocessor(&per_cu, (const void*)mk_fwd, 512, LDS_BYTES) != hipSuccess || per_cu < 1) { fprintf(stderr, "kernel_launch: occupancy query says %d blocks/CU\n", per_cu); per_cu = 1; }
        (void)hipGetLastError();
        if (cus != 256) fprintf(stderr, "kernel_launch: built for a 256-CU device (one 256 x 256 unit per workgroup in the fused final-norm phase); this device has %d CUs: the output will be wrong\n", cus);
        grid = cus;
    }
    if (grid < 0) return;
    (void)hipMemsetAsync((char*)d_ws + WS_CTL, 0, CTL_ZERO_BYTES, stream);
    Args a{};
    for (int i = 0; i < 24; ++i) a.in[i] = d_in[i];
    a.out = (float*)d_out; a.ws = (unsigned char*)d_ws;
#if MK_N_LAUNCHES == 1
    a.ph_lo = 0; a.ph_hi = N_PHASES;
    hipLaunchKernelGGL(mk_fwd, dim3(grid), dim3(512), LDS_BYTES, stream, a);
#else
    for (int li = 0; li < N_PHASES; ++li) { a.ph_lo = li; a.ph_hi = li + 1; hipLaunchKernelGGL(mk_fwd, dim3(grid), dim3(512), LDS_BYTES, stream, a); }
#endif
}
```

Before: 963.4 us.

## Run down-projection and PLE gate GEMMs partly in FP8 with scaled MFMA

Quantizes half of the FFN activations (first K8 channels) and the down-projection and gate weights to FP8, and uses the MX scaled 16x16x128 MFMA for those parts. The down GEMM is split into an FP8 part and a bf16 part that share one accumulator. The residual epilogue also writes an FP8 copy of h, which the gate GEMM then consumes. Global loads switch to buffer loads with 32-bit offsets. The intent is to halve operand bytes and double MFMA throughput on these GEMMs, at the cost of FP8 quantization error on activations and weights.

```diff
diff --git a/kernel.hip b/kernel.hip
--- a/kernel.hip
+++ b/kernel.hip
@@ -15,6 +15,8 @@
 typedef float f32x2 __attribute__((ext_vector_type(2)));
 typedef float f32x16 __attribute__((ext_vector_type(16)));
 typedef unsigned u32x4 __attribute__((ext_vector_type(4)));
+typedef int i32x4 __attribute__((ext_vector_type(4)));
+typedef int i32x8 __attribute__((ext_vector_type(8)));
 typedef unsigned u32x2 __attribute__((ext_vector_type(2)));
 typedef __bf16 bf16x2_t __attribute__((ext_vector_type(2)));
 
@@ -45,6 +47,8 @@
 constexpr size_t PART_ELEMS = (size_t)MTOK * PARTW;
 constexpr size_t WS_MIX  = 294 * MiB;
 constexpr size_t WS_ACT  = 214 * MiB;
+constexpr int    K8      = 2816;
+constexpr size_t WS_A8   = 304 * MiB;
 constexpr size_t WS_END  = 326 * MiB;
 static_assert(WS_ACT + (size_t)MTOK * DFF * 2 <= WS_END && WS_MIX + (size_t)MTOK * DM * 2 <= WS_END, "ws map");
 
@@ -80,6 +84,12 @@
 struct Unit { int pm, pn; };
 struct Gemm { const bf16_t* A; const bf16_t* Bt; int M, N, K; };
 
+struct OneUnit {
+    Unit u;
+    __device__ __forceinline__ bool next(int i, Unit& o) const { if (i != 0) return false; o = u; return true; }
+    __device__ __forceinline__ void a_ready(const Unit&) const {}
+    __device__ __forceinline__ void done(const Unit&) const {}
+};
 struct StaticOrder {
     int nM, nN, nwg, G, c;
     __host__ __device__ void init(int M, int N, int G_, int c_) { nM = M / BM; nN = N / BM; nwg = nM * nN; G = G_; c = c_; }
@@ -117,7 +127,7 @@
 
 
 struct EpiIn {
-    static constexpr bool PERM = true, AFTER_DRAIN = false;
+    static constexpr bool PERM = true, AFTER_DRAIN = false; static constexpr int VM_MIN = 16;
     bf16_t* qkvug; const float* rope; float* lnstat;
     __device__ __forceinline__ void operator()(f32x4 (&acc)[2][2][4][2], const Unit& u, int wr, int wc, int fr, int fq) const {
         const int t = u.pn >> 2, colt = (u.pn & 3) * BM;
@@ -178,7 +188,7 @@
 };
 
 struct EpiBf16 {
-    static constexpr bool PERM = true, AFTER_DRAIN = false;
+    static constexpr bool PERM = true, AFTER_DRAIN = false; static constexpr int VM_MIN = 16;
     bf16_t* C; int ldc;
     __device__ __forceinline__ void operator()(f32x4 (&acc)[2][2][4][2], const Unit& u, int wr, int wc, int fr, int fq) const {
         const int row0 = u.pm * BM + wr * 64 + fr, col0 = u.pn * BM + wc * 32 + 8 * fq;
@@ -191,7 +201,7 @@
     }
 };
 struct EpiF32 {
-    static constexpr bool PERM = true, AFTER_DRAIN = false;
+    static constexpr bool PERM = true, AFTER_DRAIN = false; static constexpr int VM_MIN = 32;
     float* C; int ldc;
     __device__ __forceinline__ void operator()(f32x4 (&acc)[2][2][4][2], const Unit& u, int wr, int wc, int fr, int fq) const {
         const int row0 = u.pm * BM + wr * 64 + fr, col0 = u.pn * BM + wc * 32 + 8 * fq;
@@ -208,10 +218,10 @@
     a = (f32x4){__builtin_bit_cast(float, w.x << 16), __builtin_bit_cast(float, w.x & 0xffff0000u), __builtin_bit_cast(float, w.y << 16), __builtin_bit_cast(float, w.y & 0xffff0000u)};
     b = (f32x4){__builtin_bit_cast(float, w.z << 16), __builtin_bit_cast(float, w.z & 0xffff0000u), __builtin_bit_cast(float, w.w << 16), __builtin_bit_cast(float, w.w & 0xffff0000u)};
 }
-template <int MODE>
+template <int MODE, bool F8COPY = false>
 struct EpiResid {
-    static constexpr bool PERM = true, AFTER_DRAIN = false;
-    const void* base; bf16_t* out; float* ssq; const float* sd0; const float* gmix;
+    static constexpr bool PERM = true, AFTER_DRAIN = false; static constexpr int VM_MIN = 16;
+    const void* base; bf16_t* out; float* ssq; const float* sd0; const float* gmix; unsigned char* h8 = nullptr;
     __device__ __forceinline__ void operator()(f32x4 (&acc)[2][2][4][2], const Unit& u, int wr, int wc, int fr, int fq) const {
         const int row0 = u.pm * BM + wr * 64 + fr, col0 = u.pn * BM + wc * 32 + 8 * fq;
         f32x4 gi[2][2];
@@ -238,6 +248,10 @@
                     const f32x4 h0 = b0 + acc[ai][bj][m][0], h1 = b1 + acc[ai][bj][m][1];
                     ss += dot4(h0) + dot4(h1);
                     *(u32x4*)(out + off) = pack8(h0, h1);
+                    if (F8COPY) { int w0 = 0, w1 = 0;
+                        w0 = __builtin_amdgcn_cvt_pk_fp8_f32(h0[0], h0[1], w0, false); w0 = __builtin_amdgcn_cvt_pk_fp8_f32(h0[2], h0[3], w0, true);
+                        w1 = __builtin_amdgcn_cvt_pk_fp8_f32(h1[0], h1[1], w1, false); w1 = __builtin_amdgcn_cvt_pk_fp8_f32(h1[2], h1[3], w1, true);
+                        *(u32x2*)(h8 + off) = (u32x2){(unsigned)w0, (unsigned)w1}; }
                 }
                 ss += __shfl_xor(ss, 16); ss += __shfl_xor(ss, 32);
                 if (fq == 0) unsafeAtomicAdd(ssq + row, ss);
@@ -247,8 +261,8 @@
 
 template <bool FUSED>
 struct EpiPle {
-    static constexpr bool PERM = true, AFTER_DRAIN = false;
-    const bf16_t* h; const bf16_t* upb; float* out; const float* ssq_in; float* ssq; unsigned* cnt; const float* gfin;
+    static constexpr bool PERM = true, AFTER_DRAIN = false; static constexpr int VM_MIN = 16;
+    const bf16_t* h; const bf16_t* upb; float* out; const float* ssq_in; float* ssq; unsigned* cnt; const float* gfin; float zscale = 1.0f;
     __device__ __forceinline__ void operator()(f32x4 (&acc)[2][2][4][2], const Unit& u, int wr, int wc, int fr, int fq) const {
         const int row0 = u.pm * BM + wr * 64 + fr, col0 = u.pn * BM + wc * 32 + 8 * fq;
 #pragma unroll
@@ -256,7 +270,7 @@
 #pragma unroll
             for (int m = 0; m < 4; ++m) {
                 const int row = row0 + ai * HALF + m * 16; float ss = 0.f;
-                const float rs = __builtin_amdgcn_rsqf(ssq_in[row] * (1.0f / DM) + EPS) * (-LOG2E);
+                const float rs = __builtin_amdgcn_rsqf(ssq_in[row] * (1.0f / DM) + EPS) * (-LOG2E) * zscale;
 #pragma unroll
                 for (int bj = 0; bj < 2; ++bj) {
                     const size_t off = (size_t)row * DM + col0 + bj * HALF;
@@ -279,7 +293,7 @@
         if (FUSED) {
             asm volatile("s_waitcnt vmcnt(0)" ::: "memory");
             unsigned* pc = cnt + 64 * u.pm;
-            if ((threadIdx.x & 63) == 0) (void)__hip_atomic_fetch_add(pc, 1u, __ATOMIC_RELAXED, __HIP_MEMORY_SCOPE_AGENT);
+            if (fresh_lane() == 0) (void)__hip_atomic_fetch_add(pc, 1u, __ATOMIC_RELAXED, __HIP_MEMORY_SCOPE_AGENT);
             { unsigned sp = 0;
               while ((unsigned)__builtin_amdgcn_readfirstlane((int)__hip_atomic_load(pc, __ATOMIC_RELAXED, __HIP_MEMORY_SCOPE_AGENT)) < 64u) { __builtin_amdgcn_s_sleep(2); if (++sp > (1u << 20)) break; } }
             f32x4 gf[2][2];
@@ -325,8 +339,8 @@
 }
 __device__ __forceinline__ f32x4 fma4(f32x4 a, f32x4 b, f32x4 c) { return (f32x4){__builtin_fmaf(a[0], b[0], c[0]), __builtin_fmaf(a[1], b[1], c[1]), __builtin_fmaf(a[2], b[2], c[2]), __builtin_fmaf(a[3], b[3], c[3])}; }
 struct EpiConvGlu {
-    static constexpr bool PERM = true, AFTER_DRAIN = false;
-    bf16_t* act; float* halo; const float* ssq_in; const float* cw; const float* cb; LAS unsigned char* xl;
+    static constexpr bool PERM = true, AFTER_DRAIN = false; static constexpr int VM_MIN = 32;
+    bf16_t* act; float* halo; const float* ssq_in; const float* cw; const float* cb; LAS unsigned char* xl; unsigned char* act8;
     __device__ __forceinline__ void operator()(f32x4 (&acc)[2][2][4][2], const Unit& u, int wr, int wc, int fr, int fq) const {
         const int row0 = u.pm * BM + wr * 64 + fr, cc0 = wc * 32 + 8 * fq;
 #pragma unroll
@@ -415,39 +429,49 @@
                 for (int n = 0; n < 2; ++n) { const f32x4 gq = acc[ai][0][m][n], uq = acc[ai][1][m][n];
 #pragma unroll
                     for (int j = 0; j < 4; ++j) o[n][j] = gq[j] * __builtin_amdgcn_rcpf(1.0f + __builtin_amdgcn_exp2f(gq[j] * (-LOG2E))) * uq[j]; }
-                *(u32x4*)(act + (size_t)row * DFF + chbase) = pack8(o[0], o[1]);
+                if (u.pn * HALF < K8) { int w0 = 0, w1 = 0;
+                    w0 = __builtin_amdgcn_cvt_pk_fp8_f32(o[0][0], o[0][1], w0, false); w0 = __builtin_amdgcn_cvt_pk_fp8_f32(o[0][2], o[0][3], w0, true);
+                    w1 = __builtin_amdgcn_cvt_pk_fp8_f32(o[1][0], o[1][1], w1, false); w1 = __builtin_amdgcn_cvt_pk_fp8_f32(o[1][2], o[1][3], w1, true);
+                    *(u32x2*)(act8 + (size_t)row * K8 + chbase) = (u32x2){(unsigned)w0, (unsigned)w1}; }
+                else *(u32x4*)(act + (size_t)row * (DFF - K8) + (chbase - K8)) = pack8(o[0], o[1]);
             }
     }
 };
 
-template <class Epi, class Sched, bool ALIGN_EPI = false, bool SP2 = false>
-__device__ __forceinline__ void gemm_phase(LAS unsigned char* lds, const Gemm g, const Sched& S, const Epi& E, int tid_bias = 0) {
-    const int wid = __builtin_amdgcn_readfirstlane((int)(threadIdx.x >> 6)) + tid_bias, lane = fresh_lane(), tid = wid * 64 + lane, wr = wid >> 2, wc = wid & 3, fr = lane & 15, fq = lane >> 4;
-    const int K = g.K, nt = K / BK;
+template <class Epi, class Sched, bool ALIGN_EPI, bool SP2, bool PEEL, bool FP8, bool ZERO_IN>
+__device__ __forceinline__ void gemm_phase_x(LAS unsigned char* lds, const Gemm g, const Sched& S, const Epi& E, f32x4 (&acc)[2][2][4][2], int wave_id, int tid_bias) {
+    const int wid = wave_id + tid_bias, lane = fresh_lane(), tid = wid * 64 + lane, wr = wid >> 2, wc = wid & 3, fr = lane & 15, fq = lane >> 4;
+    const int K = FP8 ? g.K / 2 : g.K, nt = K / BK;
     unsigned voffA[2], voffB[2];
 #pragma unroll
     for (int i = 0; i < 2; ++i) { int R, C; stage_rc(tid * 16 + i * 8192, R, C); const int Rb = Epi::PERM ? ((R & ~31) + perm32(R & 31)) : R;
         voffA[i] = (unsigned)(R * K + C) * 2u; voffB[i] = (unsigned)(Rb * K + C) * 2u; }
-    const size_t kstep = (size_t)(BK * 2);
-    const size_t hstep = (size_t)HALF * K * 2;
-    const size_t tstep = 2 * hstep;
+    const int kstep = BK * 2;
+    const int hstep = HALF * K * 2;
+    const int tstep = 2 * hstep;
+    const __amdgpu_buffer_rsrc_t rsA = __builtin_amdgcn_make_buffer_rsrc((void*)g.A, 0, 0x7fffffff, 0x00020000);
+    const __amdgpu_buffer_rsrc_t rsB = __builtin_amdgcn_make_buffer_rsrc((void*)g.Bt, 0, 0x7fffffff, 0x00020000);
     const unsigned ldsw = (unsigned)wid * 1024u;
     const int aoff = lds_byte(wr * 64 + fr, fq * 8), boff = lds_byte(wc * 32 + fr, fq * 8);
 #define PG8_SA(b, h) (((b) * 2 + (h)) * HTB)
 #define PG8_SB(b, h) ((4 + (b) * 2 + (h)) * HTB)
-#define PG8_STAGE(bufoff, gbase, voff) do { _Pragma("unroll") for (int _i = 0; _i < 2; ++_i) \
-        __builtin_amdgcn_global_load_lds((const unsigned*)((const char*)(gbase) + (voff)[_i]), (LAS unsigned*)(lds + (bufoff) + ldsw + _i * 8192), 16, 0, 0); } while (0)
+#define PG8_STAGE(bufoff, rs, soff, voff) do { _Pragma("unroll") for (int _i = 0; _i < 2; ++_i) \
+        __builtin_amdgcn_raw_ptr_buffer_load_lds(rs, (LAS unsigned*)(lds + (bufoff) + ldsw + _i * 8192), 16, (int)(voff)[_i], __builtin_amdgcn_readfirstlane(soff), 0, 0); } while (0)
 #define PG8_LDA(dst, b, h) do { _Pragma("unroll") for (int m = 0; m < 4; ++m) _Pragma("unroll") for (int k = 0; k < 2; ++k) dst[m][k] = *(const LAS bf16x8*)(lds + PG8_SA(b, h) + aoff + m * 2048 + k * 1024); } while (0)
 #define PG8_LDB(dst, b, h) do { _Pragma("unroll") for (int n = 0; n < 2; ++n) _Pragma("unroll") for (int k = 0; k < 2; ++k) dst[n][k] = *(const LAS bf16x8*)(lds + PG8_SB(b, h) + boff + n * 2048 + k * 1024); } while (0)
-#define PG8_MMA(ai, bj, At, Bt) do { __builtin_amdgcn_s_setprio(1); _Pragma("unroll") for (int m = 0; m < 4; ++m) _Pragma("unroll") for (int n = 0; n < 2; ++n) _Pragma("unroll") for (int k = 0; k < 2; ++k) \
-        acc[ai][bj][m][n] = __builtin_amdgcn_mfma_f32_16x16x32_bf16(Bt[n][k], At[m][k], acc[ai][bj][m][n], 0, 0, 0); __builtin_amdgcn_s_setprio(0); } while (0)
+#define PG8_MMA(ai, bj, At, Bt) do { __builtin_amdgcn_s_setprio(1); _Pragma("unroll") for (int m = 0; m < 4; ++m) _Pragma("unroll") for (int n = 0; n < 2; ++n) { \
+        if constexpr (FP8) { const i32x8 a8_ = __builtin_shufflevector(__builtin_bit_cast(i32x4, At[m][0]), __builtin_bit_cast(i32x4, At[m][1]), 0, 1, 2, 3, 4, 5, 6, 7); \
+                             const i32x8 b8_ = __builtin_shufflevector(__builtin_bit_cast(i32x4, Bt[n][0]), __builtin_bit_cast(i32x4, Bt[n][1]), 0, 1, 2, 3, 4, 5, 6, 7); \
+                             acc[ai][bj][m][n] = __builtin_amdgcn_mfma_scale_f32_16x16x128_f8f6f4(b8_, a8_, acc[ai][bj][m][n], 0, 0, 0, 0x7f7f7f7f, 0, 0x7f7f7f7f); } \
+        else { _Pragma("unroll") for (int k = 0; k < 2; ++k) acc[ai][bj][m][n] = __builtin_amdgcn_mfma_f32_16x16x32_bf16(Bt[n][k], At[m][k], acc[ai][bj][m][n], 0, 0, 0); } } \
+        __builtin_amdgcn_s_setprio(0); } while (0)
 #define PG8_WAIT_V(n) asm volatile("s_waitcnt vmcnt(" #n ")" ::: "memory")
 #define PG8_WAIT_L(n) asm volatile("s_waitcnt lgkmcnt(" #n ")" ::: "memory")
 #define PG8_BAR __builtin_amdgcn_s_barrier()
 #define PG8_SCHED __builtin_amdgcn_sched_barrier(0)
     Unit cur, nxt; int ui = 0;
     if (!S.next(0, cur)) return;
-    f32x4 acc[2][2][4][2];
+    if (ZERO_IN) {
 #pragma unroll
     for (int a = 0; a < 2; ++a)
 #pragma unroll
@@ -456,59 +480,65 @@
             for (int m = 0; m < 4; ++m)
 #pragma unroll
                 for (int n = 0; n < 2; ++n) acc[a][b][m][n] = (f32x4){0.f, 0.f, 0.f, 0.f};
+    }
     bf16x8 At[4][2], B0[2][2], B1[2][2];
-    const char* cA = (const char*)g.A + (size_t)cur.pm * tstep; const char* cB = (const char*)g.Bt + (size_t)cur.pn * tstep;
+    int cA = cur.pm * tstep, cB = cur.pn * tstep;
     S.a_ready(cur);
     if constexpr (SP2) {
-        PG8_STAGE(PG8_SB(0, 0), cB, voffB); PG8_STAGE(PG8_SB(0, 1), cB + hstep, voffB); PG8_STAGE(PG8_SA(0, 0), cA, voffA); PG8_STAGE(PG8_SA(0, 1), cA + hstep, voffA);
+        PG8_STAGE(PG8_SB(0, 0), rsB, cB, voffB); PG8_STAGE(PG8_SB(0, 1), rsB, cB + hstep, voffB); PG8_STAGE(PG8_SA(0, 0), rsA, cA, voffA); PG8_STAGE(PG8_SA(0, 1), rsA, cA + hstep, voffA);
         if (wr == 1) PG8_BAR;
         PG8_WAIT_V(2); PG8_BAR;
-        PG8_STAGE(PG8_SB(1, 0), cB + kstep, voffB); PG8_STAGE(PG8_SA(1, 0), cA + kstep, voffA); PG8_STAGE(PG8_SB(1, 1), cB + hstep + kstep, voffB);
+        PG8_STAGE(PG8_SB(1, 0), rsB, cB + kstep, voffB); PG8_STAGE(PG8_SA(1, 0), rsA, cA + kstep, voffA); PG8_STAGE(PG8_SB(1, 1), rsB, cB + hstep + kstep, voffB);
         PG8_WAIT_V(6); PG8_BAR;
     } else {
-        PG8_STAGE(PG8_SB(0, 0), cB, voffB); PG8_STAGE(PG8_SA(0, 0), cA, voffA); PG8_STAGE(PG8_SB(0, 1), cB + hstep, voffB); PG8_STAGE(PG8_SA(0, 1), cA + hstep, voffA);
+        PG8_STAGE(PG8_SB(0, 0), rsB, cB, voffB); PG8_STAGE(PG8_SA(0, 0), rsA, cA, voffA); PG8_STAGE(PG8_SB(0, 1), rsB, cB + hstep, voffB); PG8_STAGE(PG8_SA(0, 1), rsA, cA + hstep, voffA);
         if (wr == 1) PG8_BAR;
         PG8_WAIT_V(4); PG8_BAR;
-        PG8_STAGE(PG8_SB(1, 0), cB + kstep, voffB); PG8_STAGE(PG8_SA(1, 0), cA + kstep, voffA); PG8_STAGE(PG8_SB(1, 1), cB + hstep + kstep, voffB);
+        PG8_STAGE(PG8_SB(1, 0), rsB, cB + kstep, voffB); PG8_STAGE(PG8_SA(1, 0), rsA, cA + kstep, voffA); PG8_STAGE(PG8_SB(1, 1), rsB, cB + hstep + kstep, voffB);
         PG8_WAIT_V(6); PG8_BAR;
     }
     for (;;) {
         const bool has_next = S.next(ui + 1, nxt);
-        const char* nA = has_next ? (const char*)g.A + (size_t)nxt.pm * tstep : cA; const char* nB = has_next ? (const char*)g.Bt + (size_t)nxt.pn * tstep : cB;
-        for (int t = 0; t < nt; t += 2) {
-            const bool last = (t == nt - 2);
-            const char* a1 = cA + (size_t)(t + 1) * kstep;
-            const char* a2 = last ? nA : cA + (size_t)(t + 2) * kstep; const char* b2 = last ? nB : cB + (size_t)(t + 2) * kstep;
-            const char* a3 = a2 + kstep; const char* b3 = b2 + kstep;
-            if (last && has_next) S.a_ready(nxt);
-            if constexpr (SP2) {
-            PG8_LDB(B0, 0, 0); PG8_LDB(B1, 0, 1); PG8_SCHED; PG8_LDA(At, 0, 0); PG8_STAGE(PG8_SA(1, 1), a1 + hstep, voffA);
-            PG8_WAIT_V(8); PG8_WAIT_L(0); PG8_BAR; PG8_MMA(0, 0, At, B0); PG8_MMA(0, 1, At, B1); PG8_BAR; PG8_SCHED;
-            PG8_LDA(At, 0, 1); PG8_STAGE(PG8_SB(0, 0), b2, voffB); PG8_STAGE(PG8_SB(0, 1), b2 + hstep, voffB); PG8_STAGE(PG8_SA(0, 0), a2, voffA);
-            PG8_WAIT_V(8); PG8_WAIT_L(0); PG8_BAR; PG8_MMA(1, 0, At, B0); PG8_MMA(1, 1, At, B1); PG8_BAR; PG8_SCHED;
-            PG8_LDB(B0, 1, 0); PG8_LDB(B1, 1, 1); PG8_SCHED; PG8_LDA(At, 1, 0); PG8_STAGE(PG8_SA(0, 1), a2 + hstep, voffA);
-            PG8_WAIT_V(8); PG8_WAIT_L(0); PG8_BAR; PG8_MMA(0, 0, At, B0); PG8_MMA(0, 1, At, B1); PG8_BAR; PG8_SCHED;
-            PG8_LDA(At, 1, 1); PG8_STAGE(PG8_SB(1, 0), b3, voffB); PG8_STAGE(PG8_SB(1, 1), b3 + hstep, voffB); PG8_STAGE(PG8_SA(1, 0), a3, voffA);
-            PG8_WAIT_V(8); PG8_WAIT_L(0); PG8_BAR; PG8_MMA(1, 0, At, B0); PG8_MMA(1, 1, At, B1); PG8_BAR; PG8_SCHED;
-            } else {
-            PG8_LDB(B0, 0, 0); PG8_SCHED; PG8_LDA(At, 0, 0); PG8_STAGE(PG8_SA(1, 1), a1 + hstep, voffA);
-            PG8_WAIT_L(8); PG8_BAR; PG8_WAIT_L(0); PG8_MMA(0, 0, At, B0); PG8_BAR; PG8_SCHED;
-            PG8_LDB(B1, 0, 1); PG8_STAGE(PG8_SB(0, 0), b2, voffB);
-            PG8_BAR; PG8_WAIT_L(0); PG8_MMA(0, 1, At, B1); PG8_BAR;
-            PG8_LDA(At, 0, 1); PG8_STAGE(PG8_SA(0, 0), a2, voffA);
-            PG8_BAR; PG8_WAIT_L(0); PG8_MMA(1, 0, At, B0); PG8_BAR; PG8_SCHED;
-            PG8_STAGE(PG8_SB(0, 1), b2 + hstep, voffB);
-            PG8_WAIT_V(6); PG8_BAR; PG8_MMA(1, 1, At, B1); PG8_BAR;
-            PG8_LDB(B0, 1, 0); PG8_SCHED; PG8_LDA(At, 1, 0); PG8_STAGE(PG8_SA(0, 1), a2 + hstep, voffA);
-            PG8_WAIT_L(8); PG8_BAR; PG8_WAIT_L(0); PG8_MMA(0, 0, At, B0); PG8_BAR; PG8_SCHED;
-            PG8_LDB(B1, 1, 1); PG8_STAGE(PG8_SB(1, 0), b3, voffB);
-            PG8_BAR; PG8_WAIT_L(0); PG8_MMA(0, 1, At, B1); PG8_BAR;
-            PG8_LDA(At, 1, 1); PG8_STAGE(PG8_SA(1, 0), a3, voffA);
-            PG8_BAR; PG8_WAIT_L(0); PG8_MMA(1, 0, At, B0); PG8_BAR; PG8_SCHED;
-            PG8_STAGE(PG8_SB(1, 1), b3 + hstep, voffB);
-            PG8_WAIT_V(6); PG8_BAR; PG8_MMA(1, 1, At, B1); PG8_BAR;
-            }
-        }
+        const int nA = has_next ? nxt.pm * tstep : cA, nB = has_next ? nxt.pn * tstep : cB;
+#define PG8_ITER(WV12, WV3, SA11) do { \
+            const bool last = (t == nt - 2); \
+            const int a1 = cA + (t + 1) * kstep; \
+            const int a2 = last ? nA : cA + (t + 2) * kstep, b2 = last ? nB : cB + (t + 2) * kstep; \
+            const int a3 = a2 + kstep, b3 = b2 + kstep; \
+            if (last && has_next) S.a_ready(nxt); \
+            if constexpr (SP2) { \
+            PG8_LDB(B0, 0, 0); PG8_LDB(B1, 0, 1); PG8_SCHED; PG8_LDA(At, 0, 0); if (SA11) PG8_STAGE(PG8_SA(1, 1), rsA, a1 + hstep, voffA); \
+            WV12; PG8_WAIT_L(0); PG8_BAR; PG8_MMA(0, 0, At, B0); PG8_MMA(0, 1, At, B1); PG8_BAR; PG8_SCHED; \
+            PG8_LDA(At, 0, 1); PG8_STAGE(PG8_SB(0, 0), rsB, b2, voffB); PG8_STAGE(PG8_SB(0, 1), rsB, b2 + hstep, voffB); PG8_STAGE(PG8_SA(0, 0), rsA, a2, voffA); \
+            WV12; PG8_WAIT_L(0); PG8_BAR; PG8_MMA(1, 0, At, B0); PG8_MMA(1, 1, At, B1); PG8_BAR; PG8_SCHED; \
+            PG8_LDB(B0, 1, 0); PG8_LDB(B1, 1, 1); PG8_SCHED; PG8_LDA(At, 1, 0); PG8_STAGE(PG8_SA(0, 1), rsA, a2 + hstep, voffA); \
+            WV3; PG8_WAIT_L(0); PG8_BAR; PG8_MMA(0, 0, At, B0); PG8_MMA(0, 1, At, B1); PG8_BAR; PG8_SCHED; \
+            PG8_LDA(At, 1, 1); PG8_STAGE(PG8_SB(1, 0), rsB, b3, voffB); PG8_STAGE(PG8_SB(1, 1), rsB, b3 + hstep, voffB); PG8_STAGE(PG8_SA(1, 0), rsA, a3, voffA); \
+            PG8_WAIT_V(8); PG8_WAIT_L(0); PG8_BAR; PG8_MMA(1, 0, At, B0); PG8_MMA(1, 1, At, B1); PG8_BAR; PG8_SCHED; \
+            if (PEEL && last && has_next) PG8_STAGE(PG8_SA(1, 1), rsA, a3 + hstep, voffA); \
+            } else { \
+            PG8_LDB(B0, 0, 0); PG8_SCHED; PG8_LDA(At, 0, 0); PG8_STAGE(PG8_SA(1, 1), rsA, a1 + hstep, voffA); \
+            PG8_WAIT_L(8); PG8_BAR; PG8_WAIT_L(0); PG8_MMA(0, 0, At, B0); PG8_BAR; PG8_SCHED; \
+            PG8_LDB(B1, 0, 1); PG8_STAGE(PG8_SB(0, 0), rsB, b2, voffB); \
+            PG8_BAR; PG8_WAIT_L(0); PG8_MMA(0, 1, At, B1); PG8_BAR; \
+            PG8_LDA(At, 0, 1); PG8_STAGE(PG8_SA(0, 0), rsA, a2, voffA); \
+            PG8_BAR; PG8_WAIT_L(0); PG8_MMA(1, 0, At, B0); PG8_BAR; PG8_SCHED; \
+            PG8_STAGE(PG8_SB(0, 1), rsB, b2 + hstep, voffB); \
+            PG8_WAIT_V(6); PG8_BAR; PG8_MMA(1, 1, At, B1); PG8_BAR; \
+            PG8_LDB(B0, 1, 0); PG8_SCHED; PG8_LDA(At, 1, 0); PG8_STAGE(PG8_SA(0, 1), rsA, a2 + hstep, voffA); \
+            PG8_WAIT_L(8); PG8_BAR; PG8_WAIT_L(0); PG8_MMA(0, 0, At, B0); PG8_BAR; PG8_SCHED; \
+            PG8_LDB(B1, 1, 1); PG8_STAGE(PG8_SB(1, 0), rsB, b3, voffB); \
+            PG8_BAR; PG8_WAIT_L(0); PG8_MMA(0, 1, At, B1); PG8_BAR; \
+            PG8_LDA(At, 1, 1); PG8_STAGE(PG8_SA(1, 0), rsA, a3, voffA); \
+            PG8_BAR; PG8_WAIT_L(0); PG8_MMA(1, 0, At, B0); PG8_BAR; PG8_SCHED; \
+            PG8_STAGE(PG8_SB(1, 1), rsB, b3 + hstep, voffB); \
+            PG8_WAIT_V(6); PG8_BAR; PG8_MMA(1, 1, At, B1); PG8_BAR; \
+            } \
+        } while (0)
+        int t = 0;
+        if (SP2 && PEEL && ui > 0) { PG8_ITER(asm volatile("s_waitcnt vmcnt(%0)" :: "n"(8 + Epi::VM_MIN) : "memory"), asm volatile("s_waitcnt vmcnt(%0)" :: "n"(8 + Epi::VM_MIN) : "memory"), false); t = 2; }
+        for (; t < nt; t += 2) PG8_ITER(PG8_WAIT_V(8), PG8_WAIT_V(8), true);
+#undef PG8_ITER
         if constexpr (ALIGN_EPI) { if (wr == 0) PG8_BAR; }
         if constexpr (!Epi::AFTER_DRAIN) { const int l2 = fresh_lane(); E(acc, cur, wr, wc, l2 & 15, l2 >> 4); S.done(cur); }
         if (!has_next) break;
@@ -537,6 +567,25 @@
 #undef PG8_BAR
 #undef PG8_SCHED
 }
+template <class Epi, class Sched, bool ALIGN_EPI = false, bool SP2 = false, bool PEEL = false, bool FP8 = false>
+__device__ __forceinline__ void gemm_phase(LAS unsigned char* lds, const Gemm g, const Sched& S, const Epi& E, int wave_id, int tid_bias = 0) {
+    f32x4 acc[2][2][4][2];
+    gemm_phase_x<Epi, Sched, ALIGN_EPI, SP2, PEEL, FP8, true>(lds, g, S, E, acc, wave_id, tid_bias);
+}
+struct EpiScale {
+    static constexpr bool PERM = true, AFTER_DRAIN = false; static constexpr int VM_MIN = 0;
+    float sc;
+    __device__ __forceinline__ void operator()(f32x4 (&acc)[2][2][4][2], const Unit&, int, int, int, int) const {
+#pragma unroll
+        for (int a = 0; a < 2; ++a)
+#pragma unroll
+            for (int b = 0; b < 2; ++b)
+#pragma unroll
+                for (int m = 0; m < 4; ++m)
+#pragma unroll
+                    for (int n = 0; n < 2; ++n) acc[a][b][m][n] = acc[a][b][m][n] * sc;
+    }
+};
 }
 
 #define XB_TMO      128
@@ -552,9 +601,9 @@
 __device__ __forceinline__ unsigned xb_xcc_id() { return (unsigned)__builtin_amdgcn_s_getreg((3 << 11) | 20) & 0xFu; }
 #define XB_SPIN(cond, bar) do { unsigned _sp = 0; while (cond) { __builtin_amdgcn_s_sleep(1); \
     if ((++_sp & 255u) == 0u) { if (xb_ld(&(bar)[XB_TMO])) break; if (_sp > XB_SPIN_CAP) { atomicAdd(&(bar)[XB_TMO], 1u); break; } } } } while (0)
-struct XcdBarrier { unsigned* bar; unsigned x; volatile LAS unsigned* st; };
+struct XcdBarrier { unsigned* bar; unsigned x; volatile LAS unsigned* st; int wave; };
 __device__ __forceinline__ XcdBarrier xcd_barrier_post(unsigned* bar, volatile LAS unsigned* st) {
-    XcdBarrier b; b.bar = bar; b.x = xb_xcc_id(); b.st = st;
+    XcdBarrier b; b.bar = bar; b.x = xb_xcc_id(); b.st = st; b.wave = __builtin_amdgcn_readfirstlane((int)(threadIdx.x >> 6));
     if (threadIdx.x == 0) (void)xb_add(&bar[XB_XCNT(b.x)], 1u);
     return b;
 }
@@ -574,7 +623,7 @@
 __device__ __forceinline__ void xcd_barrier(const XcdBarrier& b) {
     asm volatile("s_waitcnt vmcnt(0)" ::: "memory");
     __syncthreads();
-    if (threadIdx.x == 0) {
+    if (b.wave == 0 && fresh_lane() == 0) {
         unsigned* bar = b.bar;
         __builtin_amdgcn_s_waitcnt(0);
         unsigned nloc = b.st[0], nx = b.st[1];
@@ -615,12 +664,13 @@
 #pragma unroll
     for (int i = 0; i < 16; ++i) v[i] = __builtin_nontemporal_load((const f32x4*)(src + (size_t)(4 * i) * N));
 }
+constexpr float W8_SCALE = 64.0f;
 template <int MODE>
 __device__ __forceinline__ void conv_store(f32x4 (&v)[16], int K, int N, bf16_t* WT, LAS float* scr, int item, int lane, const float* gk = nullptr) {
     const int nblk = N / 64, kb = item / nblk, nb = item % nblk, k0 = 64 * kb, n0 = 64 * nb;
     const int lr = lane >> 4, lc = (lane & 15) * 4;
 #pragma unroll
-    for (int i = 0; i < 16; ++i) { if (gk) v[i] = v[i] * gk[k0 + 4 * i + lr];
+    for (int i = 0; i < 16; ++i) { if (gk) v[i] = v[i] * (gk[k0 + 4 * i + lr] * (MODE == 2 ? W8_SCALE : 1.0f)); else if (MODE == 2) v[i] = v[i] * W8_SCALE;
         LAS float* d = scr + (4 * i + lr) * 65 + lc; d[0] = v[i][0]; d[1] = v[i][1]; d[2] = v[i][2]; d[3] = v[i][3]; }
     LDS_WAIT(); asm volatile("" ::: "memory");
     int r0 = n0;
@@ -628,8 +678,13 @@
     const int c = lane & 7;
 #pragma unroll
     for (int j = 0; j < 8; ++j) { const int n = (lane >> 3) + 8 * j; const LAS float* sp = scr + (8 * c) * 65 + n;
+        if (MODE == 2) { int w0 = 0, w1 = 0;
+            w0 = __builtin_amdgcn_cvt_pk_fp8_f32(sp[0], sp[65], w0, false); w0 = __builtin_amdgcn_cvt_pk_fp8_f32(sp[2 * 65], sp[3 * 65], w0, true);
+            w1 = __builtin_amdgcn_cvt_pk_fp8_f32(sp[4 * 65], sp[5 * 65], w1, false); w1 = __builtin_amdgcn_cvt_pk_fp8_f32(sp[6 * 65], sp[7 * 65], w1, true);
+            *(u32x2*)((unsigned char*)WT + (size_t)(r0 + n) * K + k0 + 8 * c) = (u32x2){(unsigned)w0, (unsigned)w1}; }
+        else {
         u32x4 o; o.x = pk2(sp[0], sp[65]); o.y = pk2(sp[2 * 65], sp[3 * 65]); o.z = pk2(sp[4 * 65], sp[5 * 65]); o.w = pk2(sp[6 * 65], sp[7 * 65]);
-        *(u32x4*)(WT + (size_t)(r0 + n) * K + k0 + 8 * c) = o; }
+        *(u32x4*)(WT + (size_t)(r0 + n) * K + k0 + 8 * c) = o; } }
     LDS_WAIT(); asm volatile("" ::: "memory");
 }
 template <int MODE>
@@ -661,7 +716,9 @@
             if ((int)i0 >= per) break;
             { const int it = sh * per + (int)i0;
                 if (seg == 0) { if (it < IT_OUT) conv_pair<0>(F.w_out, DM, DM, (bf16_t*)(ws + WS_WOUTT), scr, it, F.lane); else conv_pair<1>(F.w_up, DM, NUP, (bf16_t*)(ws + WS_WUPT), scr, it - IT_OUT, F.lane, F.g_ffn); }
-                else { if (it < IT_DN) conv_pair<0>(F.w_down, DFF, DM, (bf16_t*)(ws + WS_WDT), scr, it, F.lane); else conv_pair<0>(F.w_gate, DM, DM, (bf16_t*)(ws + WS_WGT), scr, it - IT_DN, F.lane, F.g_ple); } }
+                else { if (it < IT_DN) { if (it < (K8 / 64) * (DM / 64)) conv_pair<2>(F.w_down, K8, DM, (bf16_t*)(ws + WS_WDT), scr, it, F.lane);
+                                        else conv_pair<0>(F.w_down, DFF - K8, DM, (bf16_t*)(ws + WS_WDT + (size_t)DM * K8) - K8, scr, it, F.lane); }
+                       else conv_pair<2>(F.w_gate, DM, DM, (bf16_t*)(ws + WS_WGT), scr, it - IT_DN, F.lane, F.g_ple); } }
         }
     }
 }
@@ -770,15 +827,11 @@
             if ((i & 3) == 0) { const int ks = i >> 2; pw = (ks < 2) ? att_pack8(e0, 8 * (ks & 1)) : att_pack8(e1, 8 * (ks & 1)); }
             const bf16x8 vf = (bf16x8){flo[i % NB][0], flo[i % NB][1], flo[i % NB][2], flo[i % NB][3], fhi[i % NB][0], fhi[i % NB][1], fhi[i % NB][2], fhi[i % NB][3]};
             o[i & 3] = MF32(__builtin_bit_cast(bf16x8, pw), vf, o[i & 3]);
-            if (TRACK && i > 0) { s0 = fadd_s(s0, e0[i]); s1 = fadd_s(s1, e1[i]); }
+            if (i > 0) { s0 = fadd_s(s0, e0[i]); s1 = fadd_s(s1, e1[i]); }
             if (TRACK && HAS_CUR && i > 0) { if (i & 1) mx0 = fmax3_s(mx0, c0[i], c1[i]); else mx1 = fmax3_s(mx1, c0[i], c1[i]); }
             ATT_SBAR();
         }
 #undef ATT_VRD
-    }
-    if (!TRACK) {
-#pragma unroll
-        for (int i = 1; i < 16; ++i) { s0 = fadd_s(s0, e0[i]); s1 = fadd_s(s1, e1[i]); }
     }
     l += s0 + s1;
     if (HAS_CUR) {
@@ -1009,7 +1062,7 @@
 #define SEAM(k) do { if (IN(k) && IN((k) + 1)) xcd_barrier(bar); } while (0)
 
     bf16_t* A = (bf16_t*)(ws + WS_A); bf16_t* HB1 = (bf16_t*)(ws + WS_A); bf16_t* HB2 = (bf16_t*)(ws + WS_H); float* SSQ = (float*)(ws + WS_SSQ);
-    bf16_t* QKVUG = (bf16_t*)(ws + WS_QKVUG); bf16_t* MIX = (bf16_t*)(ws + WS_MIX); bf16_t* ACT = (bf16_t*)(ws + WS_ACT);
+    bf16_t* QKVUG = (bf16_t*)(ws + WS_QKVUG); bf16_t* MIX = (bf16_t*)(ws + WS_MIX); unsigned char* ACT8 = ws + WS_ACT; bf16_t* ACT = (bf16_t*)(ws + WS_ACT + (size_t)MTOK * K8);
     float* HALO = (float*)(ws + WS_HALO);
 
     if (IN(0)) { p0_prologue(F); }
@@ -1017,7 +1070,7 @@
     if (IN(1)) {
         { pg8::Gemm g{A, (const bf16_t*)(ws + WS_WINT), MTOK, NIN, DM}; pg8::StaticOrder S; S.init(MTOK, NIN, F.G, (int)blockIdx.x);
           pg8::EpiIn E{QKVUG, (const float*)(ws + WS_ROPE), (float*)(ws + WS_LNST)};
-          pg8::gemm_phase<pg8::EpiIn, pg8::StaticOrder, true, true>(F.lds, g, S, E); }
+          pg8::gemm_phase<pg8::EpiIn, pg8::StaticOrder, true, true, true>(F.lds, g, S, E, F.wave); }
         if (F.G == 256) {
             if (blockIdx.x < 128) { if (F.tid == 0) (void)q_add((unsigned*)(ws + WS_CTL) + CW_DONE1, 1u); } else conv_drain(F, 0, 128u);
         }
@@ -1037,13 +1090,13 @@
     if (IN(3)) {
         pg8::Gemm g{MIX, (const bf16_t*)(ws + WS_WOUTT), MTOK, DM, DM}; pg8::StaticOrder S; S.init(MTOK, DM, F.G, (int)blockIdx.x);
         pg8::EpiResid<2> E{HB1, HB1, SSQ, SSQ + 3 * MTOK, F.g_mix};
-        pg8::gemm_phase<pg8::EpiResid<2>, pg8::StaticOrder, true, true>(F.lds, g, S, E);
+        pg8::gemm_phase<pg8::EpiResid<2>, pg8::StaticOrder, true, true>(F.lds, g, S, E, F.wave);
     }
     SEAM(3);
     if (IN(4)) {
         pg8::Gemm g{HB1, (const bf16_t*)(ws + WS_WUPT), MTOK, NUP, DM}; pg8::StaticOrder S; S.init(MTOK, NUP, F.G, (int)blockIdx.x);
-        pg8::EpiConvGlu E{ACT, HALO, SSQ, F.conv_w, F.conv_b, F.lds + XLDS_OFF};
-        pg8::gemm_phase<pg8::EpiConvGlu, pg8::StaticOrder, true, true>(F.lds, g, S, E);
+        pg8::EpiConvGlu E{ACT, HALO, SSQ, F.conv_w, F.conv_b, F.lds + XLDS_OFF, ACT8};
+        pg8::gemm_phase<pg8::EpiConvGlu, pg8::StaticOrder, true, true, true>(F.lds, g, S, E, F.wave);
         {
             const bool split = (F.G == 256), is_long = split && blockIdx.x < 128;
             pg8::SmallOrder S2;
@@ -1053,7 +1106,7 @@
             S2.first += zero;
             pg8::Gemm g2{(const bf16_t*)(ws + WS_PB), (const bf16_t*)(ws + WS_WPUT), MTOK, DM, PLE};
             pg8::EpiBf16 E2{(bf16_t*)(ws + WS_UPB), DM};
-            pg8::gemm_phase<pg8::EpiBf16, pg8::SmallOrder, false, true>(F.lds, g2, S2, E2, zero);
+            pg8::gemm_phase<pg8::EpiBf16, pg8::SmallOrder, false, true, true>(F.lds, g2, S2, E2, F.wave, zero);
             if (split) { if (is_long) { if (F.tid == 0) (void)q_add((unsigned*)(ws + WS_CTL) + CW_DONE4, 1u); } else conv_drain(F, 1, 128u); }
         }
     }
@@ -1072,23 +1125,33 @@
             const float gq = F.conv_w[ch] * rp[gi] + F.conv_w[NUP + ch] * rc[gi] + F.conv_w[2 * NUP + ch] * rn[gi] + F.conv_b[ch];
             const float uq = F.conv_w[DFF + ch] * rp[ui] + F.conv_w[NUP + DFF + ch] * rc[ui] + F.conv_w[2 * NUP + DFF + ch] * rn[ui] + F.conv_b[DFF + ch];
             const size_t row = (size_t)bnd * 256 - 1 + w;
-            ACT[row * DFF + ch] = (bf16_t)f2bf(gq * __builtin_amdgcn_rcpf(1.0f + __builtin_amdgcn_exp2f(gq * (-LOG2E))) * uq);
+            const float av = gq * __builtin_amdgcn_rcpf(1.0f + __builtin_amdgcn_exp2f(gq * (-LOG2E))) * uq;
+            if (ch < K8) ACT8[row * K8 + ch] = (unsigned char)(__builtin_amdgcn_cvt_pk_fp8_f32(av, 0.f, 0, false) & 0xff);
+            else ACT[row * (DFF - K8) + (ch - K8)] = (bf16_t)f2bf(av);
         }
         conv_drain(F, 1, 0u);
     }
     SEAM(5);
     if (IN(6)) {
-        pg8::Gemm g{ACT, (const bf16_t*)(ws + WS_WDT), MTOK, DM, DFF}; pg8::StaticOrder S; S.init(MTOK, DM, F.G, (int)blockIdx.x);
-        pg8::EpiResid<1> E{HB1, HB2, SSQ + MTOK, nullptr, nullptr};
-        pg8::gemm_phase<pg8::EpiResid<1>, pg8::StaticOrder, true, true>(F.lds, g, S, E);
+        pg8::StaticOrder S; S.init(MTOK, DM, F.G, (int)blockIdx.x);
+        for (int ui = 0; ; ++ui) {
+            pg8::OneUnit S1; if (!S.next(ui, S1.u)) break;
+            f32x4 acc5[2][2][4][2];
+            { pg8::Gemm g8{(const bf16_t*)ACT8, (const bf16_t*)(ws + WS_WDT), MTOK, DM, K8};
+              pg8::EpiScale E8{1.0f / W8_SCALE};
+              pg8::gemm_phase_x<pg8::EpiScale, pg8::OneUnit, true, true, false, true, true>(F.lds, g8, S1, E8, acc5, F.wave, 0); }
+            { pg8::Gemm g{ACT, (const bf16_t*)(ws + WS_WDT + (size_t)DM * K8), MTOK, DM, DFF - K8};
+              pg8::EpiResid<1, true> E{HB1, HB2, SSQ + MTOK, nullptr, nullptr, ws + WS_A8};
+              pg8::gemm_phase_x<pg8::EpiResid<1, true>, pg8::OneUnit, true, true, false, false, false>(F.lds, g, S1, E, acc5, F.wave, 0); }
+        }
     }
     SEAM(6);
     if (IN(7)) {
         bf16_t* UPB = (bf16_t*)(ws + WS_UPB);
         int zero = 0; asm volatile("" : "+s"(zero));
-        pg8::Gemm g{HB2, (const bf16_t*)(ws + WS_WGT), MTOK, DM, DM}; pg8::StaticOrder S; S.init(MTOK, DM, F.G, (int)blockIdx.x + zero);
-        pg8::EpiPle<true> E{HB2, UPB, F.out, SSQ + MTOK, SSQ + 2 * MTOK, (unsigned*)(ws + WS_CTL) + CW_PANEL, F.g_final};
-        pg8::gemm_phase<pg8::EpiPle<true>, pg8::StaticOrder, true, true>(F.lds, g, S, E, zero);
+        pg8::Gemm g{(const bf16_t*)(ws + WS_A8), (const bf16_t*)(ws + WS_WGT), MTOK, DM, DM}; pg8::StaticOrder S; S.init(MTOK, DM, F.G, (int)blockIdx.x + zero);
+        pg8::EpiPle<true> E{HB2, UPB, F.out, SSQ + MTOK, SSQ + 2 * MTOK, (unsigned*)(ws + WS_CTL) + CW_PANEL, F.g_final, 1.0f / W8_SCALE};
+        pg8::gemm_phase<pg8::EpiPle<true>, pg8::StaticOrder, true, true, false, true>(F.lds, g, S, E, F.wave, zero);
     }
 #undef IN
 #undef SEAM
```

Result: faster. 907.4 us (-5.8%).
